# Optimization experiments

Measured on AMD Instinct MI355X. Metric: run time of the kernel, lower is better.

The kernel has to match this reference:

```python
"""Hybrid autoregressive decoder trunk: DEPTH layers with parallel head groups (Hymba-style).

Each layer: RMSNorm -> ONE combined input projection whose columns are partitioned into
  (a) MoBA block-sparse causal attention group (6 heads x 64, NoPE),
  (b) Mamba-2 SSD group (6 heads x 64, 2 B/C groups, state 128, causal depthwise conv on x/B/C,
      chunked scan, SiLU gate + gated RMSNorm),
  (c) multi-scale causal pooling group (4 channel groups x 64, trailing windows 2/4/8/16),
-> concatenation over head groups -> ONE output projection -> residual add,
then RMSNorm -> dense SwiGLU FFN -> residual add. A final RMSNorm closes the trunk.

Inputs: x (BATCH, SEQ, D_MODEL) float32 plus per-layer parameters stacked on a leading DEPTH axis.
Output: (BATCH, SEQ, D_MODEL).
"""
import math
import jax, jax.numpy as jnp
from jax import lax

D_MODEL = 1024
BATCH = 8
SEQ = 2048
DEPTH = 4

ATTN_HEADS = 6
ATTN_HEAD_DIM = 64
ATTN_WIDTH = ATTN_HEADS * ATTN_HEAD_DIM
MOBA_BLOCK = 256
MOBA_TOPK = 3
MOBA_QUERY_CHUNK = 64
SSD_HEADS = 6
SSD_HEAD_DIM = 64
SSD_WIDTH = SSD_HEADS * SSD_HEAD_DIM
SSD_GROUPS = 2
SSD_STATE = 128
SSD_CONV = 4
SSD_CHUNK = 128
XBC_WIDTH = SSD_WIDTH + 2 * SSD_GROUPS * SSD_STATE
POOL_WINDOWS = (2, 4, 8, 16)
POOL_GROUPS = len(POOL_WINDOWS)
POOL_GROUP_DIM = 64
POOL_WIDTH = POOL_GROUPS * POOL_GROUP_DIM
MIX_WIDTH = ATTN_WIDTH + SSD_WIDTH + POOL_WIDTH
IN_PROJ_WIDTH = 3 * ATTN_WIDTH + SSD_WIDTH + XBC_WIDTH + SSD_HEADS + POOL_WIDTH
FFN_HIDDEN = ((8 * D_MODEL // 3 + 255) // 256) * 256
NORM_EPS = 1e-6
NEG_INF = -1e30


def rmsnorm(x, g):
    xf = x.astype(jnp.float32)
    xf = xf * lax.rsqrt(jnp.mean(xf * xf, axis=-1, keepdims=True) + NORM_EPS)
    return xf.astype(x.dtype) * g


def causal_depthwise_conv(x, w, b):
    k_width, ch = w.shape
    y = lax.conv_general_dilated(
        x, w[:, None, :], window_strides=(1,), padding=[(k_width - 1, 0)],
        dimension_numbers=('NWC', 'WIO', 'NWC'), feature_group_count=ch)
    return y + b


def moba_attention(q, k, v):
    bsz, n_heads, seq, hd = q.shape
    n_blocks = -(-seq // MOBA_BLOCK)
    pad = n_blocks * MOBA_BLOCK - seq
    k_p = jnp.pad(k, ((0, 0), (0, 0), (0, pad), (0, 0)))
    v_p = jnp.pad(v, ((0, 0), (0, 0), (0, pad), (0, 0)))
    k_blocks = k_p.reshape(bsz, n_heads, n_blocks, MOBA_BLOCK, hd)
    v_blocks = v_p.reshape(bsz, n_heads, n_blocks, MOBA_BLOCK, hd)
    k_mean = jnp.mean(k_blocks, axis=3)
    n_sel = min(MOBA_TOPK, n_blocks)
    scale = hd ** -0.5
    b_idx = jnp.arange(bsz)[:, None, None, None]
    h_idx = jnp.arange(n_heads)[None, :, None, None]
    block_ids = jnp.arange(n_blocks)

    def query_chunk(c):
        q0 = c * MOBA_QUERY_CHUNK
        qc = lax.dynamic_slice_in_dim(q, q0, MOBA_QUERY_CHUNK, axis=2)
        blk = q0 // MOBA_BLOCK
        gate = jnp.einsum('bhqd,bhnd->bhqn', qc, k_mean).astype(jnp.float32)
        gate = jnp.where(block_ids < blk, gate, NEG_INF)
        _, idx = lax.top_k(gate, n_sel)
        valid = jnp.arange(n_sel) < blk
        k_sel = k_blocks[b_idx, h_idx, idx]
        v_sel = v_blocks[b_idx, h_idx, idx]
        s_sel = jnp.einsum('bhqd,bhqnkd->bhqnk', qc, k_sel).astype(jnp.float32) * scale
        s_sel = jnp.where(valid[:, None], s_sel, NEG_INF)
        s_sel = s_sel.reshape(bsz, n_heads, MOBA_QUERY_CHUNK, n_sel * MOBA_BLOCK)
        k_own = lax.dynamic_index_in_dim(k_blocks, blk, axis=2, keepdims=False)
        v_own = lax.dynamic_index_in_dim(v_blocks, blk, axis=2, keepdims=False)
        s_own = jnp.einsum('bhqd,bhkd->bhqk', qc, k_own).astype(jnp.float32) * scale
        q_pos = q0 + jnp.arange(MOBA_QUERY_CHUNK)
        k_pos = blk * MOBA_BLOCK + jnp.arange(MOBA_BLOCK)
        s_own = jnp.where(k_pos[None, :] <= q_pos[:, None], s_own, NEG_INF)
        p = jax.nn.softmax(jnp.concatenate([s_sel, s_own], axis=-1), axis=-1).astype(v.dtype)
        p_sel = p[..., :n_sel * MOBA_BLOCK].reshape(bsz, n_heads, MOBA_QUERY_CHUNK, n_sel, MOBA_BLOCK)
        p_own = p[..., n_sel * MOBA_BLOCK:]
        return (jnp.einsum('bhqnk,bhqnkd->bhqd', p_sel, v_sel)
                + jnp.einsum('bhqk,bhkd->bhqd', p_own, v_own))

    out = lax.map(query_chunk, jnp.arange(seq // MOBA_QUERY_CHUNK))
    return out.transpose(1, 0, 3, 2, 4).reshape(bsz, seq, n_heads * hd)


def ssd_mixer(xbc, z, dt_raw, conv_w, conv_b, dt_bias, a_log, d_skip, norm_w):
    bsz, seq, _ = xbc.shape
    n_chunks = seq // SSD_CHUNK
    rep = SSD_HEADS // SSD_GROUPS
    xbc = jax.nn.silu(causal_depthwise_conv(xbc, conv_w, conv_b)).astype(jnp.float32)
    xs, b_in, c_in = jnp.split(xbc, [SSD_WIDTH, SSD_WIDTH + SSD_GROUPS * SSD_STATE], axis=-1)
    x_h = xs.reshape(bsz, seq, SSD_HEADS, SSD_HEAD_DIM)
    b_h = jnp.repeat(b_in.reshape(bsz, seq, SSD_GROUPS, SSD_STATE), rep, axis=2)
    c_h = jnp.repeat(c_in.reshape(bsz, seq, SSD_GROUPS, SSD_STATE), rep, axis=2)
    dt = jax.nn.softplus(dt_raw.astype(jnp.float32) + dt_bias.astype(jnp.float32))
    a = -jnp.exp(a_log.astype(jnp.float32))

    def chunks(t):
        return t.reshape((bsz, n_chunks, SSD_CHUNK) + t.shape[2:])

    xdt = chunks(x_h * dt[..., None])
    b_c, c_c = chunks(b_h), chunks(c_h)
    a_cum = jnp.cumsum(chunks(dt * a).transpose(0, 3, 1, 2), axis=-1)
    causal = jnp.tril(jnp.ones((SSD_CHUNK, SSD_CHUNK), dtype=bool))
    decay = jnp.exp(jnp.where(causal, a_cum[..., :, None] - a_cum[..., None, :], -jnp.inf))
    y_diag = jnp.einsum('bclhn,bcshn,bhcls,bcshp->bclhp', c_c, b_c, decay, xdt)
    decay_to_end = jnp.exp(a_cum[..., -1:] - a_cum)
    states = jnp.einsum('bclhn,bhcl,bclhp->bchpn', b_c, decay_to_end, xdt)
    chunk_decay = jnp.exp(a_cum[..., -1])

    def step(h, inp):
        st, d = inp
        return h * d[..., None, None] + st, h

    _, prev = lax.scan(step, jnp.zeros_like(states[:, 0]),
                       (states.transpose(1, 0, 2, 3, 4), chunk_decay.transpose(2, 0, 1)))
    prev = prev.transpose(1, 0, 2, 3, 4)
    y_off = jnp.einsum('bclhn,bchpn,bhcl->bclhp', c_c, prev, jnp.exp(a_cum))
    y = (y_diag + y_off).reshape(bsz, seq, SSD_HEADS, SSD_HEAD_DIM) + x_h * d_skip.astype(jnp.float32)[:, None]
    y = y.reshape(bsz, seq, SSD_WIDTH) * jax.nn.silu(z.astype(jnp.float32))
    yg = y.reshape(bsz, seq, SSD_GROUPS, SSD_WIDTH // SSD_GROUPS)
    yg = yg * lax.rsqrt(jnp.mean(yg * yg, axis=-1, keepdims=True) + NORM_EPS)
    return (yg.reshape(bsz, seq, SSD_WIDTH) * norm_w.astype(jnp.float32)).astype(z.dtype)


def pool_mixer(p, pool_w, pool_scale):
    bsz, seq, _ = p.shape
    pg = p.astype(jnp.float32).reshape(bsz, seq, POOL_GROUPS, POOL_GROUP_DIM)
    csum = jnp.concatenate([jnp.zeros_like(pg[:, :1]), jnp.cumsum(pg, axis=1)], axis=1)
    t = jnp.arange(seq)[:, None]
    win = jnp.asarray(POOL_WINDOWS, dtype=jnp.int32)[None, :]
    start = jnp.maximum(t + 1 - win, 0)
    lower = csum[:, start, jnp.arange(POOL_GROUPS)[None, :], :]
    count = jnp.minimum(t + 1, win).astype(jnp.float32)
    mean = (csum[:, 1:] - lower) / count[None, :, :, None]
    mixed = jnp.einsum('bsgc,gcd->bsgd', mean - pg, pool_w.astype(jnp.float32))
    return (mixed.reshape(bsz, seq, POOL_WIDTH) * pool_scale.astype(jnp.float32)).astype(p.dtype)


def hybrid_layer(x, norm_mix, w_in, conv_w, conv_b, dt_bias, a_log, d_skip, ssd_norm,
                 pool_w, pool_scale, w_out, norm_ffn, w_gate_up, w_down):
    bsz, seq, _ = x.shape
    h = rmsnorm(x, norm_mix)
    u = h @ w_in
    sizes = (ATTN_WIDTH, ATTN_WIDTH, ATTN_WIDTH, SSD_WIDTH, XBC_WIDTH, SSD_HEADS, POOL_WIDTH)
    offsets = []
    acc = 0
    for s in sizes[:-1]:
        acc += s
        offsets.append(acc)
    q, k, v, z, xbc, dt_raw, p_in = jnp.split(u, offsets, axis=-1)

    def heads(t):
        return t.reshape(bsz, seq, ATTN_HEADS, ATTN_HEAD_DIM).transpose(0, 2, 1, 3)

    y_attn = moba_attention(heads(q), heads(k), heads(v))
    y_ssd = ssd_mixer(xbc, z, dt_raw, conv_w, conv_b, dt_bias, a_log, d_skip, ssd_norm)
    y_pool = pool_mixer(p_in, pool_w, pool_scale)
    x = x + jnp.concatenate([y_attn, y_ssd, y_pool], axis=-1) @ w_out
    h = rmsnorm(x, norm_ffn)
    gate, up = jnp.split(h @ w_gate_up, 2, axis=-1)
    return x + (jax.nn.silu(gate) * up) @ w_down


def setup_inputs(seed: int = 0) -> dict:
    key = jax.random.key(seed)
    ks = jax.random.split(key, 16)
    nrm = jax.random.normal
    dt0 = jnp.exp(jax.random.uniform(ks[5], (DEPTH, SSD_HEADS), minval=math.log(1e-3), maxval=math.log(1e-1)))
    return {
        'x': nrm(ks[0], (BATCH, SEQ, D_MODEL), jnp.float32),
        'norm_mix': 1.0 + 0.05 * nrm(ks[1], (DEPTH, D_MODEL), jnp.float32),
        'w_in': nrm(ks[2], (DEPTH, D_MODEL, IN_PROJ_WIDTH), jnp.float32) * D_MODEL ** -0.5,
        'conv_w': nrm(ks[3], (DEPTH, SSD_CONV, XBC_WIDTH), jnp.float32) * SSD_CONV ** -0.5,
        'conv_b': 0.02 * nrm(ks[4], (DEPTH, XBC_WIDTH), jnp.float32),
        'dt_bias': dt0 + jnp.log(-jnp.expm1(-dt0)),
        'a_log': jnp.log(jax.random.uniform(ks[6], (DEPTH, SSD_HEADS), minval=1.0, maxval=16.0)),
        'd_skip': 1.0 + 0.1 * nrm(ks[7], (DEPTH, SSD_HEADS), jnp.float32),
        'ssd_norm': 1.0 + 0.05 * nrm(ks[8], (DEPTH, SSD_WIDTH), jnp.float32),
        'pool_w': nrm(ks[9], (DEPTH, POOL_GROUPS, POOL_GROUP_DIM, POOL_GROUP_DIM), jnp.float32) * POOL_GROUP_DIM ** -0.5,
        'pool_scale': 1.0 + 0.1 * nrm(ks[10], (DEPTH, POOL_WIDTH), jnp.float32),
        'w_out': nrm(ks[11], (DEPTH, MIX_WIDTH, D_MODEL), jnp.float32) * MIX_WIDTH ** -0.5,
        'norm_ffn': 1.0 + 0.05 * nrm(ks[12], (DEPTH, D_MODEL), jnp.float32),
        'w_gate_up': nrm(ks[13], (DEPTH, D_MODEL, 2 * FFN_HIDDEN), jnp.float32) * D_MODEL ** -0.5,
        'w_down': nrm(ks[14], (DEPTH, FFN_HIDDEN, D_MODEL), jnp.float32) * FFN_HIDDEN ** -0.5,
        'norm_final': 1.0 + 0.05 * nrm(ks[15], (D_MODEL,), jnp.float32),
    }


def reference(x, norm_mix, w_in, conv_w, conv_b, dt_bias, a_log, d_skip, ssd_norm,
              pool_w, pool_scale, w_out, norm_ffn, w_gate_up, w_down, norm_final):
    for l in range(DEPTH):
        x = hybrid_layer(x, norm_mix[l], w_in[l], conv_w[l], conv_b[l], dt_bias[l], a_log[l],
                         d_skip[l], ssd_norm[l], pool_w[l], pool_scale[l], w_out[l],
                         norm_ffn[l], w_gate_up[l], w_down[l])
    return rmsnorm(x, norm_final)
```

## Files before the change

### kernel.hip

```cpp
#include <hip/hip_runtime.h>
#include <hip/hip_cooperative_groups.h>
#include <cstdio>
#include <cstdint>
namespace cg = cooperative_groups;
namespace pg8 {
#define PG8_LAS __attribute__((address_space(3)))
typedef unsigned short bf16_t;
typedef short bf16x8 __attribute__((ext_vector_type(8)));
typedef float f32x4 __attribute__((ext_vector_type(4)));
typedef unsigned u32x4 __attribute__((ext_vector_type(4)));
constexpr int BM = 256, BK = 64, HALF = 128, HTB = HALF * BK * 2  , STAGE_BYTES = 8 * HTB, NXCD = 8, WGM = 8;

__host__ __device__ __forceinline__ int lds_byte(int r, int c) { const int st = (r >> 4) * 2 + (c >> 5), rr = r & 15, cc = c & 31, ob = rr * 64 + cc * 2; return st * 1024 + (ob ^ (((ob >> 9) & 1) << 5)); }
__host__ __device__ __forceinline__ void stage_rc(int b, int& R, int& C) { const int st = b / 1024, sb = b % 1024, swz = sb ^ (((sb >> 9) & 1) << 5); R = (st >> 1) * 16 + swz / 64; C = (st & 1) * 32 + (swz % 64) / 2; }
__host__ __device__ __forceinline__ int perm32(int rho) { const int n = rho >> 4, i = rho & 15; return 8 * (i >> 2) + 4 * n + (i & 3); }

struct Unit { int pm, pn; };
struct Gemm { const bf16_t* A; const bf16_t* Bt; int M, N, K; };

struct StaticOrder {
    int nM, nN, nwg, G, c;
    __host__ __device__ void init(int M, int N, int G_, int c_) { nM = M / BM; nN = N / BM; nwg = nM * nN; G = G_; c = c_; }
    __host__ __device__ bool next(int i, Unit& u) const {
        const long L = (long)i * G + c; if (L >= nwg) return false;
        int wgid = (int)L; { const int q = nwg / NXCD, r = nwg % NXCD, xcd = wgid % NXCD, off = wgid / NXCD; wgid = (xcd < r ? xcd * (q + 1) : r * (q + 1) + (xcd - r) * q) + off; }
        const int nig = WGM * nN, gid = wgid / nig, fm = gid * WGM, gsz = (nM - fm) < WGM ? (nM - fm) : WGM;
        u.pm = fm + ((wgid % nig) % gsz); u.pn = (wgid % nig) / gsz; return true;
    }
    __device__ __forceinline__ void a_ready(const Unit&) const {}
    __device__ __forceinline__ void done(const Unit&) const {}
};

__device__ __forceinline__ unsigned cvt_pk_bf16(float lo, float hi) { unsigned r; asm volatile("v_cvt_pk_bf16_f32 %0, %1, %2" : "=v"(r) : "v"(lo), "v"(hi)); return r; }
struct EpiStoreBf16 {
    static constexpr bool PERM = true, AFTER_DRAIN = false;
    bf16_t* O; int ldc;
    __device__ __forceinline__ void operator()(const f32x4 (&acc)[2][2][4][2], const Unit& u, int wr, int wc, int fr, int fq) const {
        const int row0 = u.pm * BM + wr * 64 + fr; const int col0 = u.pn * BM + wc * 32 + 8 * fq;
#pragma unroll
        for (int ai = 0; ai < 2; ++ai)
#pragma unroll
            for (int m = 0; m < 4; ++m) { bf16_t* rowp = O + (size_t)(row0 + ai * HALF + m * 16) * ldc + col0;
#pragma unroll
                for (int bj = 0; bj < 2; ++bj) { const f32x4 v0 = acc[ai][bj][m][0], v1 = acc[ai][bj][m][1];
                    u32x4 w; w.x = cvt_pk_bf16(v0[0], v0[1]); w.y = cvt_pk_bf16(v0[2], v0[3]); w.z = cvt_pk_bf16(v1[0], v1[1]); w.w = cvt_pk_bf16(v1[2], v1[3]);
                    *(u32x4*)(rowp + bj * HALF) = w; } }
    }
};
struct EpiResidual {
    static constexpr bool PERM = true, AFTER_DRAIN = false;
    const float* R; float* X; int ld;
    __device__ __forceinline__ void operator()(const f32x4 (&acc)[2][2][4][2], const Unit& u, int wr, int wc, int fr, int fq) const {
        const int row0 = u.pm * BM + wr * 64 + fr; const int col0 = u.pn * BM + wc * 32 + 8 * fq;
#pragma unroll
        for (int ai = 0; ai < 2; ++ai)
#pragma unroll
            for (int m = 0; m < 4; ++m) { const size_t off = (size_t)(row0 + ai * HALF + m * 16) * ld + col0;
#pragma unroll
                for (int bj = 0; bj < 2; ++bj) {
                    const f32x4 r0 = *(const f32x4*)(R + off + bj * HALF), r1 = *(const f32x4*)(R + off + bj * HALF + 4);
                    *(f32x4*)(X + off + bj * HALF) = r0 + acc[ai][bj][m][0]; *(f32x4*)(X + off + bj * HALF + 4) = r1 + acc[ai][bj][m][1]; } __builtin_amdgcn_sched_barrier(0); }
    }
};
__device__ __forceinline__ float silu_f(float g) { return g * __builtin_amdgcn_rcpf(1.f + __expf(-g)); }
struct EpiSwiGLU {
    static constexpr bool PERM = true, AFTER_DRAIN = false;
    bf16_t* O; int ldc;
    __device__ __forceinline__ void operator()(const f32x4 (&acc)[2][2][4][2], const Unit& u, int wr, int wc, int fr, int fq) const {
        const int row0 = u.pm * BM + wr * 64 + fr; const int col0 = u.pn * HALF + wc * 32 + 8 * fq;
#pragma unroll
        for (int ai = 0; ai < 2; ++ai)
#pragma unroll
            for (int m = 0; m < 4; ++m) { bf16_t* rowp = O + (size_t)(row0 + ai * HALF + m * 16) * ldc + col0;
                const f32x4 g0 = acc[ai][0][m][0], g1 = acc[ai][0][m][1], u0 = acc[ai][1][m][0], u1 = acc[ai][1][m][1];
                u32x4 w; w.x = cvt_pk_bf16(silu_f(g0[0]) * u0[0], silu_f(g0[1]) * u0[1]); w.y = cvt_pk_bf16(silu_f(g0[2]) * u0[2], silu_f(g0[3]) * u0[3]);
                w.z = cvt_pk_bf16(silu_f(g1[0]) * u1[0], silu_f(g1[1]) * u1[1]); w.w = cvt_pk_bf16(silu_f(g1[2]) * u1[2], silu_f(g1[3]) * u1[3]);
                *(u32x4*)rowp = w; __builtin_amdgcn_sched_barrier(0); }
    }
};
template <class Epi, class Sched, bool ALIGN_EPI = false, bool SP2 = false>
__device__ __forceinline__ void gemm_phase(PG8_LAS unsigned char* lds, const Gemm g, const Sched& S, const Epi& E, const int tid) {
    const int wid = __builtin_amdgcn_readfirstlane(tid >> 6), lane = tid & 63, wr = wid >> 2, wc = wid & 3, fr = lane & 15, fq = lane >> 4;
    const int K = g.K, nt = K / BK;
    unsigned voffA[2], voffB[2];
#pragma unroll
    for (int i = 0; i < 2; ++i) { int R, C; stage_rc(tid * 16 + i * 8192, R, C); const int Rb = Epi::PERM ? ((R & ~31) + perm32(R & 31)) : R;
        voffA[i] = (unsigned)(R * K + C) * 2u; voffB[i] = (unsigned)(Rb * K + C) * 2u; }
    const size_t kstep = (size_t)(BK * 2);
    const size_t hstep = (size_t)HALF * K * 2;
    const size_t tstep = 2 * hstep;
    const unsigned ldsw = (unsigned)wid * 1024u;
    const int aoff = lds_byte(wr * 64 + fr, fq * 8), boff = lds_byte(wc * 32 + fr, fq * 8);
#define PG8_SA(b, h) (((b) * 2 + (h)) * HTB)
#define PG8_SB(b, h) ((4 + (b) * 2 + (h)) * HTB)
#define PG8_STAGE(bufoff, gbase, voff) do { _Pragma("unroll") for (int _i = 0; _i < 2; ++_i) \
        __builtin_amdgcn_global_load_lds((const unsigned*)((const char*)(gbase) + (voff)[_i]), (PG8_LAS unsigned*)(lds + (bufoff) + ldsw + _i * 8192), 16, 0, 0); } while (0)
#define PG8_LDA(dst, b, h) do { _Pragma("unroll") for (int m = 0; m < 4; ++m) _Pragma("unroll") for (int k = 0; k < 2; ++k) dst[m][k] = *(const PG8_LAS bf16x8*)(lds + PG8_SA(b, h) + aoff + m * 2048 + k * 1024); } while (0)
#define PG8_LDB(dst, b, h) do { _Pragma("unroll") for (int n = 0; n < 2; ++n) _Pragma("unroll") for (int k = 0; k < 2; ++k) dst[n][k] = *(const PG8_LAS bf16x8*)(lds + PG8_SB(b, h) + boff + n * 2048 + k * 1024); } while (0)
#define PG8_MMA(ai, bj, At, Bt) do { __builtin_amdgcn_s_setprio(1); _Pragma("unroll") for (int m = 0; m < 4; ++m) _Pragma("unroll") for (int n = 0; n < 2; ++n) _Pragma("unroll") for (int k = 0; k < 2; ++k) \
        acc[ai][bj][m][n] = __builtin_amdgcn_mfma_f32_16x16x32_bf16(Bt[n][k], At[m][k], acc[ai][bj][m][n], 0, 0, 0); __builtin_amdgcn_s_setprio(0); } while (0)
#define PG8_WAIT_V(n) asm volatile("s_waitcnt vmcnt(" #n ")" ::: "memory")
#define PG8_WAIT_L(n) asm volatile("s_waitcnt lgkmcnt(" #n ")" ::: "memory")
#define PG8_BAR __builtin_amdgcn_s_barrier()
#define PG8_SCHED __builtin_amdgcn_sched_barrier(0)
    Unit cur, nxt; int ui = 0;
    if (!S.next(0, cur)) return;
    f32x4 acc[2][2][4][2];
#pragma unroll
    for (int a = 0; a < 2; ++a)
#pragma unroll
        for (int b = 0; b < 2; ++b)
#pragma unroll
            for (int m = 0; m < 4; ++m)
#pragma unroll
                for (int n = 0; n < 2; ++n) acc[a][b][m][n] = (f32x4){0.f, 0.f, 0.f, 0.f};
    bf16x8 At[4][2], B0[2][2], B1[2][2];
    const char* cA = (const char*)g.A + (size_t)cur.pm * tstep; const char* cB = (const char*)g.Bt + (size_t)cur.pn * tstep;
    S.a_ready(cur);
    if constexpr (SP2) {
        PG8_STAGE(PG8_SB(0, 0), cB, voffB); PG8_STAGE(PG8_SB(0, 1), cB + hstep, voffB); PG8_STAGE(PG8_SA(0, 0), cA, voffA); PG8_STAGE(PG8_SA(0, 1), cA + hstep, voffA);
        if (wr == 1) PG8_BAR;
        PG8_WAIT_V(2); PG8_BAR;
        PG8_STAGE(PG8_SB(1, 0), cB + kstep, voffB); PG8_STAGE(PG8_SA(1, 0), cA + kstep, voffA); PG8_STAGE(PG8_SB(1, 1), cB + hstep + kstep, voffB);
        PG8_WAIT_V(6); PG8_BAR;
    } else {
        PG8_STAGE(PG8_SB(0, 0), cB, voffB); PG8_STAGE(PG8_SA(0, 0), cA, voffA); PG8_STAGE(PG8_SB(0, 1), cB + hstep, voffB); PG8_STAGE(PG8_SA(0, 1), cA + hstep, voffA);
        if (wr == 1) PG8_BAR;
        PG8_WAIT_V(4); PG8_BAR;
        PG8_STAGE(PG8_SB(1, 0), cB + kstep, voffB); PG8_STAGE(PG8_SA(1, 0), cA + kstep, voffA); PG8_STAGE(PG8_SB(1, 1), cB + hstep + kstep, voffB);
        PG8_WAIT_V(6); PG8_BAR;
    }
    for (;;) {
        const bool has_next = S.next(ui + 1, nxt);
        const char* nA = has_next ? (const char*)g.A + (size_t)nxt.pm * tstep : cA; const char* nB = has_next ? (const char*)g.Bt + (size_t)nxt.pn * tstep : cB;
        for (int t = 0; t < nt; t += 2) {
            const bool last = (t == nt - 2);
            const char* a1 = cA + (size_t)(t + 1) * kstep;
            const char* a2 = last ? nA : cA + (size_t)(t + 2) * kstep; const char* b2 = last ? nB : cB + (size_t)(t + 2) * kstep;
            const char* a3 = a2 + kstep; const char* b3 = b2 + kstep;
            if (last && has_next) S.a_ready(nxt);
            if constexpr (SP2) {
            PG8_LDB(B0, 0, 0); PG8_LDB(B1, 0, 1); PG8_SCHED; PG8_LDA(At, 0, 0); PG8_STAGE(PG8_SA(1, 1), a1 + hstep, voffA);
            PG8_WAIT_V(8); PG8_WAIT_L(0); PG8_BAR; PG8_MMA(0, 0, At, B0); PG8_MMA(0, 1, At, B1); PG8_BAR; PG8_SCHED;
            PG8_LDA(At, 0, 1); PG8_STAGE(PG8_SB(0, 0), b2, voffB); PG8_STAGE(PG8_SB(0, 1), b2 + hstep, voffB); PG8_STAGE(PG8_SA(0, 0), a2, voffA);
            PG8_WAIT_V(8); PG8_WAIT_L(0); PG8_BAR; PG8_MMA(1, 0, At, B0); PG8_MMA(1, 1, At, B1); PG8_BAR; PG8_SCHED;
            PG8_LDB(B0, 1, 0); PG8_LDB(B1, 1, 1); PG8_SCHED; PG8_LDA(At, 1, 0); PG8_STAGE(PG8_SA(0, 1), a2 + hstep, voffA);
            PG8_WAIT_V(8); PG8_WAIT_L(0); PG8_BAR; PG8_MMA(0, 0, At, B0); PG8_MMA(0, 1, At, B1); PG8_BAR; PG8_SCHED;
            PG8_LDA(At, 1, 1); PG8_STAGE(PG8_SB(1, 0), b3, voffB); PG8_STAGE(PG8_SB(1, 1), b3 + hstep, voffB); PG8_STAGE(PG8_SA(1, 0), a3, voffA);
            PG8_WAIT_V(8); PG8_WAIT_L(0); PG8_BAR; PG8_MMA(1, 0, At, B0); PG8_MMA(1, 1, At, B1); PG8_BAR; PG8_SCHED;
            } else {
            PG8_LDB(B0, 0, 0); PG8_SCHED; PG8_LDA(At, 0, 0); PG8_STAGE(PG8_SA(1, 1), a1 + hstep, voffA);
            PG8_WAIT_L(8); PG8_BAR; PG8_WAIT_L(0); PG8_MMA(0, 0, At, B0); PG8_BAR; PG8_SCHED;
            PG8_LDB(B1, 0, 1); PG8_STAGE(PG8_SB(0, 0), b2, voffB);
            PG8_BAR; PG8_WAIT_L(0); PG8_MMA(0, 1, At, B1); PG8_BAR;
            PG8_LDA(At, 0, 1); PG8_STAGE(PG8_SA(0, 0), a2, voffA);
            PG8_BAR; PG8_WAIT_L(0); PG8_MMA(1, 0, At, B0); PG8_BAR; PG8_SCHED;
            PG8_STAGE(PG8_SB(0, 1), b2 + hstep, voffB);
            PG8_WAIT_V(6); PG8_BAR; PG8_MMA(1, 1, At, B1); PG8_BAR;
            PG8_LDB(B0, 1, 0); PG8_SCHED; PG8_LDA(At, 1, 0); PG8_STAGE(PG8_SA(0, 1), a2 + hstep, voffA);
            PG8_WAIT_L(8); PG8_BAR; PG8_WAIT_L(0); PG8_MMA(0, 0, At, B0); PG8_BAR; PG8_SCHED;
            PG8_LDB(B1, 1, 1); PG8_STAGE(PG8_SB(1, 0), b3, voffB);
            PG8_BAR; PG8_WAIT_L(0); PG8_MMA(0, 1, At, B1); PG8_BAR;
            PG8_LDA(At, 1, 1); PG8_STAGE(PG8_SA(1, 0), a3, voffA);
            PG8_BAR; PG8_WAIT_L(0); PG8_MMA(1, 0, At, B0); PG8_BAR; PG8_SCHED;
            PG8_STAGE(PG8_SB(1, 1), b3 + hstep, voffB);
            PG8_WAIT_V(6); PG8_BAR; PG8_MMA(1, 1, At, B1); PG8_BAR;
            }
        }
        if constexpr (ALIGN_EPI) { if (wr == 0) PG8_BAR; }
        if constexpr (!Epi::AFTER_DRAIN) { E(acc, cur, wr, wc, fr, fq); S.done(cur); }
        if (!has_next) break;
#pragma unroll
        for (int a = 0; a < 2; ++a)
#pragma unroll
            for (int b = 0; b < 2; ++b)
#pragma unroll
                for (int m = 0; m < 4; ++m)
#pragma unroll
                    for (int n = 0; n < 2; ++n) acc[a][b][m][n] = (f32x4){0.f, 0.f, 0.f, 0.f};
        cur = nxt; cA = nA; cB = nB; ++ui;
        if constexpr (ALIGN_EPI) { if (wr == 1) PG8_BAR; }
    }
    PG8_WAIT_V(0);
    if constexpr (!ALIGN_EPI) { if (wr == 0) PG8_BAR; }
    PG8_BAR;
    if constexpr (Epi::AFTER_DRAIN) { E.fused(acc, cur, wr, wc, fr, fq, lds, wid, lane); S.done(cur); }
#undef PG8_SA
#undef PG8_SB
#undef PG8_STAGE
#undef PG8_LDA
#undef PG8_LDB
#undef PG8_MMA
#undef PG8_WAIT_V
#undef PG8_WAIT_L
#undef PG8_BAR
#undef PG8_SCHED
}
}

#define LAS __attribute__((address_space(3)))
typedef unsigned short bf16;
typedef unsigned v4u __attribute__((ext_vector_type(4)));
typedef unsigned v2u __attribute__((ext_vector_type(2)));
typedef float f32x4 __attribute__((ext_vector_type(4)));
constexpr int BATCH = 8, SEQ = 2048, T = BATCH * SEQ, D = 1024, DEPTH = 4;
constexpr int INW = 2694, NIN = 2816, FF = 2816, NGU = 5632;
constexpr int UQ = 0, UK = 384, UV = 768, UZ = 1152, UXS = 1536, UP = 2432;
constexpr int XBC = 896;
constexpr float EPS = 1e-6f;
constexpr size_t MiB = 1u << 20;
constexpr size_t WS_CTL = 0;
constexpr size_t WS_WIN = 1 * MiB, WS_WOUT = 23 * MiB, WS_WGU = 31 * MiB, WS_WD = 75 * MiB;
constexpr size_t WS_DTW = 97 * MiB, WS_PWT = WS_DTW + 128 * 1024, WS_KM = WS_DTW + 256 * 1024, WS_CD = WS_DTW + 512 * 1024;
constexpr size_t WS_DT = 98 * MiB, WS_H = 99 * MiB, WS_U = 131 * MiB, WS_ST = 219 * MiB, WS_PREV = 243 * MiB, WS_END = 255 * MiB;
constexpr int LDS_BYTES = 147456;
#ifndef NAIVE_ATTN
#define NAIVE_ATTN 0
#endif
#ifndef NAIVE_SSD
#define NAIVE_SSD 0
#endif
#ifndef NAIVE_POOL
#define NAIVE_POOL 0
#endif
#ifndef DUP_S
#define DUP_S 0
#endif
#ifndef SYNC_REP
#define SYNC_REP 1
#endif
#ifndef DUP_MIX
#define DUP_MIX 0
#endif
constexpr int NPH = 9;
constexpr int N_PHASES = 2 + DEPTH * NPH;

__device__ __forceinline__ float bf2f(unsigned short u) { return __builtin_bit_cast(float, (unsigned)u << 16); }
__device__ __forceinline__ unsigned f2bf(float f) { unsigned u = __builtin_bit_cast(unsigned, f); return (u + 0x7fffu + ((u >> 16) & 1u)) >> 16; }
__device__ __forceinline__ unsigned pk2(float lo, float hi) { return f2bf(lo) | (f2bf(hi) << 16); }
#define SWZ_XOR(v, m) __builtin_bit_cast(float, __builtin_amdgcn_ds_swizzle(__builtin_bit_cast(int, (v)), ((m) << 10) | 0x1f))
__device__ __forceinline__ float half_sum(float v) { v += SWZ_XOR(v, 1); v += SWZ_XOR(v, 2); v += SWZ_XOR(v, 4); v += SWZ_XOR(v, 8); v += SWZ_XOR(v, 16); return v; }
__device__ __forceinline__ float wave_sum(float v) {
    v = half_sum(v);
    return __builtin_bit_cast(float, __builtin_amdgcn_readlane(__builtin_bit_cast(int, v), 0)) + __builtin_bit_cast(float, __builtin_amdgcn_readlane(__builtin_bit_cast(int, v), 32));
}
__device__ __forceinline__ float wave_max(float v) {
    v = fmaxf(v, SWZ_XOR(v, 1)); v = fmaxf(v, SWZ_XOR(v, 2)); v = fmaxf(v, SWZ_XOR(v, 4)); v = fmaxf(v, SWZ_XOR(v, 8)); v = fmaxf(v, SWZ_XOR(v, 16));
    return fmaxf(__builtin_bit_cast(float, __builtin_amdgcn_readlane(__builtin_bit_cast(int, v), 0)), __builtin_bit_cast(float, __builtin_amdgcn_readlane(__builtin_bit_cast(int, v), 32)));
}
__device__ __forceinline__ float silu(float g) { return g / (1.f + __expf(-g)); }

struct Params { const float* in[16]; float* out; unsigned char* ws; int ph_lo, ph_hi; };
enum { I_X = 0, I_NMIX, I_WIN, I_CONVW, I_CONVB, I_DTB, I_ALOG, I_DSKIP, I_SSDN, I_POOLW, I_POOLS, I_WOUT, I_NFFN, I_WGU, I_WD, I_NFIN };

__device__ __forceinline__ void transpose_item(const float* W, int srcN, int c0, int k0, bf16* WT, int dstK, int n0, LAS float* scr, int lane) {
    if (c0 >= 0) {
#pragma unroll 8
        for (int i = 0; i < 32; ++i) { const int kk = 2 * i + (lane >> 5); scr[kk * 33 + (lane & 31)] = W[(size_t)(k0 + kk) * srcN + c0 + (lane & 31)]; }
    }
    asm volatile("s_waitcnt lgkmcnt(0)" ::: "memory");
    const int c = lane & 7;
#pragma unroll
    for (int j = 0; j < 4; ++j) { const int n = (lane >> 3) + 8 * j; const LAS float* s = scr + (8 * c) * 33 + n;
        v4u o = {0u, 0u, 0u, 0u};
        if (c0 >= 0) { o.x = pk2(s[0 * 33], s[1 * 33]); o.y = pk2(s[2 * 33], s[3 * 33]); o.z = pk2(s[4 * 33], s[5 * 33]); o.w = pk2(s[6 * 33], s[7 * 33]); }
        *(v4u*)(WT + (size_t)(n0 + n) * dstK + k0 + 8 * c) = o; }
    asm volatile("s_waitcnt lgkmcnt(0)" ::: "memory");
}
__device__ __forceinline__ void phase_prologue(const Params& P, LAS unsigned char* lds, int bid, int G, int tid, int wid, int lane) {
    LAS float* scr = (LAS float*)lds + wid * (64 * 33);
    const int gw = bid * 8 + wid, nw = G * 8;
    for (int it = gw; it < DEPTH * 6144; it += nw) {
        const int l = it / 6144; int r = it % 6144;
        if (r < 1408) { const int nb = r >> 4, kb = r & 15, n0 = nb * 32; const int c0 = n0 < 2432 ? n0 : (n0 < 2688 ? n0 + 6 : -1);
            transpose_item(P.in[I_WIN] + (size_t)l * D * INW, INW, c0, kb * 64, (bf16*)(P.ws + WS_WIN) + (size_t)l * NIN * D, D, n0, scr, lane); }
        else if (r < 1920) { r -= 1408; const int nb = r >> 4, kb = r & 15;
            transpose_item(P.in[I_WOUT] + (size_t)l * D * D, D, nb * 32, kb * 64, (bf16*)(P.ws + WS_WOUT) + (size_t)l * D * D, D, nb * 32, scr, lane); }
        else if (r < 4736) { r -= 1920; const int nb = r >> 4, kb = r & 15, n0 = nb * 32, pn = n0 >> 8, rr = n0 & 255; const int c0 = rr < 128 ? 128 * pn + rr : FF + 128 * pn + (rr - 128);
            transpose_item(P.in[I_WGU] + (size_t)l * D * NGU, NGU, c0, kb * 64, (bf16*)(P.ws + WS_WGU) + (size_t)l * NGU * D, D, n0, scr, lane); }
        else { r -= 4736; const int nb = r / 44, kb = r % 44;
            transpose_item(P.in[I_WD] + (size_t)l * FF * D, D, nb * 32, kb * 64, (bf16*)(P.ws + WS_WD) + (size_t)l * D * FF, FF, nb * 32, scr, lane); }
    }
    const int gt = bid * 512 + tid, nt = G * 512;
    float* dtw = (float*)(P.ws + WS_DTW);
    for (int i = gt; i < DEPTH * 8 * D; i += nt) { const int l = i / (8 * D), j = (i / D) & 7, k = i % D; dtw[i] = j < 6 ? P.in[I_WIN][((size_t)l * D + k) * INW + 2432 + j] : 0.f; }
    bf16* pwt = (bf16*)(P.ws + WS_PWT);
    for (int i = gt; i < DEPTH * 4 * 64 * 64; i += nt) { const int lg = i >> 12, d = (i >> 6) & 63, c = i & 63; pwt[i] = (bf16)f2bf(P.in[I_POOLW][(lg * 64 + c) * 64 + d]); }
}

__device__ __forceinline__ void phase_norm(const Params& P, int l, int mode, int bid, int G, int wid, int lane) {
    const float* X = (mode == 0 && l == 0) ? P.in[I_X] : P.out;
    const float* g = mode == 0 ? P.in[I_NMIX] + l * D : (mode == 1 ? P.in[I_NFFN] + l * D : P.in[I_NFIN]);
    bf16* H = (bf16*)(P.ws + WS_H);
    const float* dtw = (const float*)(P.ws + WS_DTW) + (size_t)l * 8 * D;
    float* DT = (float*)(P.ws + WS_DT);
    f32x4 gv[4];
#pragma unroll
    for (int j = 0; j < 4; ++j) gv[j] = *(const f32x4*)(g + 4 * lane + 256 * j);
    for (int row = bid * 8 + wid; row < T; row += G * 8) {
        const float* xr = X + (size_t)row * D + 4 * lane;
        f32x4 v[4]; float s = 0.f;
#pragma unroll
        for (int j = 0; j < 4; ++j) { v[j] = *(const f32x4*)(xr + 256 * j); s += (v[j].x * v[j].x + v[j].y * v[j].y) + (v[j].z * v[j].z + v[j].w * v[j].w); }
        const float rstd = rsqrtf(wave_sum(s) * (1.f / D) + EPS);
#pragma unroll
        for (int j = 0; j < 4; ++j) v[j] = (v[j] * rstd) * gv[j];
        if (mode == 2) {
#pragma unroll
            for (int j = 0; j < 4; ++j) *(f32x4*)(P.out + (size_t)row * D + 4 * lane + 256 * j) = v[j];
        } else {
            v2u* o8 = (v2u*)(H + (size_t)row * D + 4 * lane);
#pragma unroll
            for (int j = 0; j < 4; ++j) { v2u o; o.x = pk2(v[j].x, v[j].y); o.y = pk2(v[j].z, v[j].w); o8[64 * j] = o; }
            if (mode == 0) {
                float mine = 0.f;
#pragma unroll
                for (int q = 0; q < 6; ++q) { float a = 0.f;
#pragma unroll
                    for (int j = 0; j < 4; ++j) { const f32x4 w = *(const f32x4*)(dtw + q * D + 4 * lane + 256 * j); a += (v[j].x * w.x + v[j].y * w.y) + (v[j].z * w.z + v[j].w * w.w); }
                    a = wave_sum(a); if (lane == q) mine = a; }
                if (lane < 6) { const float z = mine + P.in[I_DTB][l * 6 + lane]; DT[(size_t)row * 8 + lane] = fmaxf(z, 0.f) + log1pf(__expf(-fabsf(z))); }
            }
        }
    }
}
__device__ __forceinline__ void naive_kmean(const Params& P, int bid, int tid) {
    const bf16* U = (const bf16*)(P.ws + WS_U); float* KM = (float*)(P.ws + WS_KM);
    const int i = bid * 512 + tid;
    if (i < BATCH * 6 * 8 * 64) { const int d = i & 63, j = (i >> 6) & 7, bh = i >> 9, b = bh / 6, h = bh % 6;
        float s = 0.f; for (int r = 0; r < 256; ++r) s += bf2f(U[(size_t)(b * SEQ + j * 256 + r) * NIN + UK + h * 64 + d]);
        KM[i] = s * (1.f / 256.f); }
}
__device__ __forceinline__ void naive_attn_query(const Params& P, int qi, int lane) {
    const bf16* U = (const bf16*)(P.ws + WS_U); const float* KM = (const float*)(P.ws + WS_KM); bf16* MIX = (bf16*)(P.ws + WS_H);
    const int t = qi & 2047, bh = qi >> 11, b = bh / 6, h = bh % 6, blk = t >> 8;
    float q[64];
    { const v4u* qp = (const v4u*)(U + (size_t)(b * SEQ + t) * NIN + UQ + h * 64);
#pragma unroll
      for (int c = 0; c < 8; ++c) { const v4u w = qp[c]; q[8*c] = bf2f(w.x & 0xffff); q[8*c+1] = bf2f(w.x >> 16); q[8*c+2] = bf2f(w.y & 0xffff); q[8*c+3] = bf2f(w.y >> 16);
          q[8*c+4] = bf2f(w.z & 0xffff); q[8*c+5] = bf2f(w.z >> 16); q[8*c+6] = bf2f(w.w & 0xffff); q[8*c+7] = bf2f(w.w >> 16); } }
    unsigned sel = 0;
    if (blk <= 3) sel = (1u << blk) - 1u;
    else {
        float gate[8];
        const float qd = bf2f(U[(size_t)(b * SEQ + t) * NIN + UQ + h * 64 + lane]);
#pragma unroll
        for (int j = 0; j < 8; ++j) { const float g = wave_sum(qd * KM[((size_t)bh * 8 + j) * 64 + lane]); gate[j] = j < blk ? g : -3e38f; }
#pragma unroll
        for (int r = 0; r < 3; ++r) { int best = 0; float bv = -3.4e38f;
#pragma unroll
            for (int j = 0; j < 8; ++j) { const bool ok = !((sel >> j) & 1u) && gate[j] > bv; bv = ok ? gate[j] : bv; best = ok ? j : best; }
            sel |= 1u << best; }
    }
#pragma unroll 1
    for (int dh = 0; dh < 2; ++dh) {
        float m = -1e30f, lsum = 0.f, o[32];
#pragma unroll
        for (int d = 0; d < 32; ++d) o[d] = 0.f;
        for (int jb = 0; jb <= blk; ++jb) {
            const bool own = jb == blk;
            if (!own && !((sel >> jb) & 1u)) continue;
            const int kend = own ? (t & 255) + 1 : 256;
            for (int kk = lane; kk < kend; kk += 64) {
                const v4u* kp = (const v4u*)(U + (size_t)(b * SEQ + jb * 256 + kk) * NIN + UK + h * 64);
                float s = 0.f;
#pragma unroll
                for (int c = 0; c < 8; ++c) { const v4u w = kp[c];
                    s += q[8*c] * bf2f(w.x & 0xffff) + q[8*c+1] * bf2f(w.x >> 16) + q[8*c+2] * bf2f(w.y & 0xffff) + q[8*c+3] * bf2f(w.y >> 16)
                       + q[8*c+4] * bf2f(w.z & 0xffff) + q[8*c+5] * bf2f(w.z >> 16) + q[8*c+6] * bf2f(w.w & 0xffff) + q[8*c+7] * bf2f(w.w >> 16); }
                s *= 0.125f;
                const float mn = fmaxf(m, s), a = __expf(m - mn), p = __expf(s - mn);
                lsum = lsum * a + p; m = mn;
                const v4u* vp = (const v4u*)((const bf16*)kp + 384 + dh * 32);
#pragma unroll
                for (int c = 0; c < 4; ++c) { const v4u w = vp[c];
                    o[8*c] = o[8*c] * a + p * bf2f(w.x & 0xffff); o[8*c+1] = o[8*c+1] * a + p * bf2f(w.x >> 16); o[8*c+2] = o[8*c+2] * a + p * bf2f(w.y & 0xffff); o[8*c+3] = o[8*c+3] * a + p * bf2f(w.y >> 16);
                    o[8*c+4] = o[8*c+4] * a + p * bf2f(w.z & 0xffff); o[8*c+5] = o[8*c+5] * a + p * bf2f(w.z >> 16); o[8*c+6] = o[8*c+6] * a + p * bf2f(w.w & 0xffff); o[8*c+7] = o[8*c+7] * a + p * bf2f(w.w >> 16); }
            }
        }
        const float M = wave_max(m), sc = __expf(m - M);
        const float L = wave_sum(lsum * sc);
        float outv = 0.f;
#pragma unroll
        for (int d = 0; d < 32; ++d) { const float s = wave_sum(o[d] * sc); outv = lane == d ? s : outv; }
        if (lane < 32) MIX[(size_t)(b * SEQ + t) * D + h * 64 + dh * 32 + lane] = (bf16)f2bf(outv / L);
    }
}
__device__ __forceinline__ void naive_ssd(const Params& P, int l, int bh, LAS unsigned char* lds, int tid) {
    const bf16* U = (const bf16*)(P.ws + WS_U); const float* DT = (const float*)(P.ws + WS_DT); float* YT = (float*)(P.ws + WS_ST);
    const int b = bh / 6, h = bh % 6, g = h / 3;
    LAS float* xs = (LAS float*)lds; LAS float* Bs = xs + 32 * 64; LAS float* Cs = Bs + 32 * 128; LAS float* dts = Cs + 32 * 128; LAS float* dAs = dts + 32;
    const float a = -__expf(P.in[I_ALOG][l * 6 + h]), Dk = P.in[I_DSKIP][l * 6 + h];
    const float* cw = P.in[I_CONVW] + (size_t)l * 4 * XBC; const float* cb = P.in[I_CONVB] + (size_t)l * XBC;
    const int p = tid >> 3, ns = (tid & 7) * 16;
    float hst[16];
#pragma unroll
    for (int i = 0; i < 16; ++i) hst[i] = 0.f;
    for (int t0 = 0; t0 < SEQ; t0 += 32) {
        __syncthreads();
        for (int idx = tid; idx < 32 * 320; idx += 512) {
            const int tt = idx / 320, c = idx % 320;
            const int ch = c < 64 ? h * 64 + c : (c < 192 ? 384 + g * 128 + (c - 64) : 640 + g * 128 + (c - 192));
            float acc = cb[ch];
#pragma unroll
            for (int k = 0; k < 4; ++k) { const int ts = t0 + tt - 3 + k; if (ts >= 0) acc += cw[k * XBC + ch] * bf2f(U[(size_t)(b * SEQ + ts) * NIN + UXS + ch]); }
            const float v = silu(acc);
            if (c < 64) xs[tt * 64 + c] = v; else if (c < 192) Bs[tt * 128 + c - 64] = v; else Cs[tt * 128 + c - 192] = v;
        }
        if (tid < 32) { const float dt = DT[(size_t)(b * SEQ + t0 + tid) * 8 + h]; dts[tid] = dt; dAs[tid] = __expf(dt * a); }
        __syncthreads();
        for (int tt = 0; tt < 32; ++tt) {
            const float xv = xs[tt * 64 + p], dA = dAs[tt], coef = dts[tt] * xv;
            float y = 0.f;
#pragma unroll
            for (int i = 0; i < 16; ++i) { hst[i] = hst[i] * dA + coef * Bs[tt * 128 + ns + i]; y += hst[i] * Cs[tt * 128 + ns + i]; }
            y += SWZ_XOR(y, 1); y += SWZ_XOR(y, 2); y += SWZ_XOR(y, 4);
            if ((tid & 7) == 0) { const size_t row = (size_t)(b * SEQ + t0 + tt);
                const float z = bf2f(U[row * NIN + UZ + h * 64 + p]);
                YT[row * 384 + h * 64 + p] = (y + Dk * xv) * silu(z); }
        }
    }
}
__device__ __forceinline__ void naive_ssd_norm(const Params& P, int l, int bid, int G, int wid, int lane) {
    const float* YT = (const float*)(P.ws + WS_ST); bf16* MIX = (bf16*)(P.ws + WS_H);
    for (int it = bid * 8 + wid; it < T * 2; it += G * 8) {
        const int row = it >> 1, g = it & 1;
        const float* y = YT + (size_t)row * 384 + g * 192;
        const float v0 = y[lane], v1 = y[lane + 64], v2 = y[lane + 128];
        const float r = rsqrtf(wave_sum(v0 * v0 + v1 * v1 + v2 * v2) * (1.f / 192.f) + EPS);
        const float* nw = P.in[I_SSDN] + l * 384 + g * 192;
        bf16* o = MIX + (size_t)row * D + 384 + g * 192;
        o[lane] = (bf16)f2bf(v0 * r * nw[lane]); o[lane + 64] = (bf16)f2bf(v1 * r * nw[lane + 64]); o[lane + 128] = (bf16)f2bf(v2 * r * nw[lane + 128]);
    }
}
__device__ __forceinline__ void naive_pool(const Params& P, int l, int item, LAS unsigned char* lds, int tid) {
    const bf16* U = (const bf16*)(P.ws + WS_U); bf16* MIX = (bf16*)(P.ws + WS_H);
    LAS float* diff = (LAS float*)lds;
    const int tok0 = item * 8;
    __syncthreads();
    for (int idx = tid; idx < 8 * 256; idx += 512) { const int tt = idx >> 8, c = idx & 255, g = c >> 6, W = 2 << g; const int row = tok0 + tt, pos = row & (SEQ - 1);
        const int cnt = pos + 1 < W ? pos + 1 : W; float s = 0.f;
        for (int i = 0; i < cnt; ++i) s += bf2f(U[(size_t)(row - i) * NIN + UP + c]);
        diff[idx] = s / (float)cnt - bf2f(U[(size_t)row * NIN + UP + c]); }
    __syncthreads();
    for (int idx = tid; idx < 8 * 256; idx += 512) { const int tt = idx >> 8, dc = idx & 255, g = dc >> 6, dd = dc & 63;
        const float* w = P.in[I_POOLW] + ((size_t)(l * 4 + g) * 64) * 64 + dd; float acc = 0.f;
        for (int c = 0; c < 64; ++c) acc += diff[tt * 256 + g * 64 + c] * w[c * 64];
        MIX[(size_t)(tok0 + tt) * D + 768 + dc] = (bf16)f2bf(acc * P.in[I_POOLS][l * 256 + dc]); }
}
typedef float f32x16 __attribute__((ext_vector_type(16)));
typedef short s16x8 __attribute__((ext_vector_type(8)));
typedef short s16x4 __attribute__((ext_vector_type(4)));
typedef short v4i16_t __attribute__((ext_vector_type(4)));
#define MFMA32(a, b, c) __builtin_amdgcn_mfma_f32_32x32x16_bf16((a), (b), (c), 0, 0, 0)
__device__ __forceinline__ s16x4 lds_tr(LAS const unsigned char* p) { return __builtin_bit_cast(s16x4, __builtin_amdgcn_ds_read_tr16_b64_v4i16((LAS v4i16_t*)p)); }
__device__ __forceinline__ float xhalf_sum(float v) { float a = v, b = v; asm volatile("s_nop 1\n\tv_permlane32_swap_b32 %0, %1" : "+v"(a), "+v"(b)); return a + b; }
__device__ __forceinline__ float xhalf_max(float v) { float a = v, b = v; asm volatile("s_nop 1\n\tv_permlane32_swap_b32 %0, %1" : "+v"(a), "+v"(b)); return fmaxf(a, b); }
typedef float f32x2_t __attribute__((ext_vector_type(2)));
typedef __bf16 bf16x2_t __attribute__((ext_vector_type(2)));
__device__ __forceinline__ unsigned cvtpk(float lo, float hi) { const f32x2_t v = {lo, hi}; const bf16x2_t b = __builtin_convertvector(v, bf16x2_t); return __builtin_bit_cast(unsigned, b); }
constexpr int AT_KS = 144;
constexpr int AT_BLK = 256 * AT_KS;
constexpr int AT_K0 = 0, AT_V0 = AT_BLK, AT_KM = 2 * AT_BLK, AT_PART = AT_KM + 8 * 64 * 4;
__device__ __forceinline__ void attn_unit(const Params& P, int b, int h, int blk, LAS unsigned char* lds, int tid, int wid, int lane) {
    const bf16* U = (const bf16*)(P.ws + WS_U); bf16* MIX = (bf16*)(P.ws + WS_H);
    const int r = lane & 31, hh = lane >> 5;
    const size_t row0 = (size_t)b * SEQ;
    LAS float* KM = (LAS float*)(lds + AT_KM);
    const int ldrow = tid >> 3, ldch = tid & 7;
    const bf16* kvbase = U + (row0 + ldrow) * NIN + UK + h * 64 + ldch * 8;
    const int ldoff = ldrow * AT_KS + ldch * 16;
    auto blk_key0 = [&](int i) { return i == 0 ? blk * 256 : (i - 1) * 256; };
    v4u kreg[4], vreg[4];
#define AT_LOAD(i) do { const bf16* p_ = kvbase + (size_t)blk_key0(i) * NIN; _Pragma("unroll") for (int j_ = 0; j_ < 4; ++j_) { kreg[j_] = *(const v4u*)(p_ + (size_t)(64 * j_) * NIN); vreg[j_] = *(const v4u*)(p_ + (size_t)(64 * j_) * NIN + 384); } } while (0)
#define AT_STORE() do { _Pragma("unroll") for (int j_ = 0; j_ < 4; ++j_) { *(LAS v4u*)(lds + AT_K0 + 64 * j_ * AT_KS + ldoff) = kreg[j_]; *(LAS v4u*)(lds + AT_V0 + 64 * j_ * AT_KS + ldoff) = vreg[j_]; } } while (0)
    AT_LOAD(0);
    __syncthreads();
    if (blk >= 4) {
        LAS float* part = (LAS float*)(lds + AT_PART);
        const int d2 = tid & 31, kg = tid >> 5;
        for (int j = 0; j < blk; ++j) {
            const unsigned* kp = (const unsigned*)(U + (row0 + j * 256 + kg * 16) * NIN + UK + h * 64) + d2;
            float s0 = 0.f, s1 = 0.f;
#pragma unroll
            for (int i = 0; i < 16; ++i) { const unsigned w = kp[(size_t)i * (NIN / 2)]; s0 += bf2f(w & 0xffff); s1 += bf2f(w >> 16); }
            part[(j * 16 + kg) * 64 + 2 * d2] = s0; part[(j * 16 + kg) * 64 + 2 * d2 + 1] = s1;
        }
        __syncthreads();
        if (tid < blk * 64) { const int j = tid >> 6, d = tid & 63; float s = 0.f;
#pragma unroll
            for (int k = 0; k < 16; ++k) s += part[(j * 16 + k) * 64 + d];
            KM[j * 64 + d] = s * (1.f / 256.f); }
    }
    AT_STORE();
    __syncthreads();
    const int qrow = blk * 256 + wid * 32 + r;
    s16x8 qf[4];
    { const v4u* qp = (const v4u*)(U + (row0 + qrow) * NIN + UQ + h * 64 + 8 * hh);
#pragma unroll
      for (int s = 0; s < 4; ++s) qf[s] = __builtin_bit_cast(s16x8, qp[2 * s]); }
    unsigned sel = (1u << blk) - 1u;
    if (blk >= 4) {
        float gate[8];
#pragma unroll
        for (int j = 0; j < 8; ++j) gate[j] = -3e38f;
#pragma unroll
        for (int j = 0; j < 7; ++j) if (j < blk) { float g = 0.f;
#pragma unroll
            for (int s = 0; s < 4; ++s) {
                const f32x4 k0 = *(LAS const f32x4*)(KM + j * 64 + 16 * s + 8 * hh), k1 = *(LAS const f32x4*)(KM + j * 64 + 16 * s + 8 * hh + 4);
                g += bf2f((unsigned short)qf[s][0]) * k0.x + bf2f((unsigned short)qf[s][1]) * k0.y + bf2f((unsigned short)qf[s][2]) * k0.z + bf2f((unsigned short)qf[s][3]) * k0.w
                   + bf2f((unsigned short)qf[s][4]) * k1.x + bf2f((unsigned short)qf[s][5]) * k1.y + bf2f((unsigned short)qf[s][6]) * k1.z + bf2f((unsigned short)qf[s][7]) * k1.w; }
            gate[j] = xhalf_sum(g); }
        sel = 0u;
#pragma unroll
        for (int t = 0; t < 3; ++t) { int best = 0; float bv = -3.4e38f;
#pragma unroll
            for (int j = 0; j < 8; ++j) { const bool ok = !((sel >> j) & 1u) && gate[j] > bv; bv = ok ? gate[j] : bv; best = ok ? j : best; }
            sel |= 1u << best; }
    }
    f32x16 o0, o1;
#pragma unroll
    for (int i = 0; i < 16; ++i) { o0[i] = 0.f; o1[i] = 0.f; }
    float m = -1e30f, lsum = 0.f;
    const float SC = 0.125f * 1.44269504088896f;
    const int i16 = lane & 15, b16 = (lane >> 4) & 1;
    const int troff = (i16 >> 2) * AT_KS + (16 * b16) * 2 + 8 * (i16 & 3);
    const int qpos = 32 * wid + r;
    for (int bi = 0; bi <= blk; ++bi) {
        if (bi < blk) AT_LOAD(bi + 1);
        const int jpast = bi - 1;
        const bool lane_on = (bi == 0) || ((sel >> jpast) & 1u);
        const bool need_blk = (bi == 0) || (__builtin_amdgcn_ballot_w64(lane_on) != 0ull);
        if (need_blk) {
            const int nt = bi == 0 ? ((32 * wid + 31) >> 6) + 1 : 4;
            for (int kt = 0; kt < nt; ++kt) {
                LAS const unsigned char* Kt = lds + AT_K0 + kt * 64 * AT_KS; LAS const unsigned char* Vt = lds + AT_V0 + kt * 64 * AT_KS;
                f32x16 sA, sB;
#pragma unroll
                for (int e = 0; e < 16; ++e) { sA[e] = 0.f; sB[e] = 0.f; }
#pragma unroll
                for (int s = 0; s < 4; ++s) {
                    const s16x8 ka = *(LAS const s16x8*)(Kt + r * AT_KS + 32 * s + 16 * hh);
                    const s16x8 kb = *(LAS const s16x8*)(Kt + (32 + r) * AT_KS + 32 * s + 16 * hh);
                    sA = MFMA32(ka, qf[s], sA); sB = MFMA32(kb, qf[s], sB);
                }
                if (bi == 0 && kt == nt - 1) {
#pragma unroll
                    for (int e = 0; e < 16; ++e) { const int kr = (e & 3) + 8 * (e >> 2) + 4 * hh;
                        if (64 * kt + kr > qpos) sA[e] = -3e38f; if (64 * kt + 32 + kr > qpos) sB[e] = -3e38f; }
                }
                float mx = fmaxf(sA[0], sB[0]);
#pragma unroll
                for (int e = 1; e < 16; ++e) mx = fmaxf(mx, fmaxf(sA[e], sB[e]));
                mx = lane_on ? mx * SC : -1e30f;
                mx = xhalf_max(mx);
                const float mn = fmaxf(m, mx);
                const float nb = lane_on ? -mn : -3e38f;
                if (__builtin_amdgcn_ballot_w64(mn > m) != 0ull) {
                    const float alpha = __builtin_amdgcn_exp2f(m - mn);
                    lsum *= alpha;
#pragma unroll
                    for (int e = 0; e < 16; ++e) { o0[e] *= alpha; o1[e] *= alpha; }
                    m = mn;
                }
                float ps = 0.f;
#pragma unroll
                for (int e = 0; e < 16; ++e) { sA[e] = __builtin_amdgcn_exp2f(__builtin_fmaf(sA[e], SC, nb)); sB[e] = __builtin_amdgcn_exp2f(__builtin_fmaf(sB[e], SC, nb)); ps += sA[e] + sB[e]; }
                lsum += ps;
#pragma unroll
                for (int sub = 0; sub < 2; ++sub)
#pragma unroll
                    for (int s2 = 0; s2 < 2; ++s2) {
                        s16x8 pb;
#pragma unroll
                        for (int jj = 0; jj < 8; jj += 2) { const float x0 = sub ? sB[8 * s2 + jj] : sA[8 * s2 + jj], x1 = sub ? sB[8 * s2 + jj + 1] : sA[8 * s2 + jj + 1];
                            const unsigned w = cvtpk(x0, x1); pb[jj] = (short)(w & 0xffff); pb[jj + 1] = (short)(w >> 16); }
                        const int klo = 32 * sub + 16 * s2 + 4 * hh;
#pragma unroll
                        for (int db = 0; db < 2; ++db) {
                            const s16x4 lo = lds_tr(Vt + klo * AT_KS + troff + 64 * db), hi = lds_tr(Vt + (klo + 8) * AT_KS + troff + 64 * db);
                            const s16x8 va = __builtin_shufflevector(lo, hi, 0, 1, 2, 3, 4, 5, 6, 7);
                            if (db == 0) o0 = MFMA32(va, pb, o0); else o1 = MFMA32(va, pb, o1);
                        }
                    }
            }
        }
        if (bi < blk) { __syncthreads(); AT_STORE(); __syncthreads(); }
    }
#undef AT_LOAD
#undef AT_STORE
    const float inv = 1.f / xhalf_sum(lsum);
    bf16* orow = MIX + (row0 + qrow) * D + h * 64 + 4 * hh;
#pragma unroll
    for (int g = 0; g < 4; ++g) {
        v2u w0, w1;
        w0.x = pk2(o0[4 * g] * inv, o0[4 * g + 1] * inv); w0.y = pk2(o0[4 * g + 2] * inv, o0[4 * g + 3] * inv);
        w1.x = pk2(o1[4 * g] * inv, o1[4 * g + 1] * inv); w1.y = pk2(o1[4 * g + 2] * inv, o1[4 * g + 3] * inv);
        *(v2u*)(orow + 8 * g) = w0; *(v2u*)(orow + 32 + 8 * g) = w1;
    }
}
constexpr int SX_S = 400, SB_S = 272;
constexpr int S_X = 0, S_B = 51200, S_C = 86016, S_PREV = 120832, S_DT = 138240, S_AC = S_DT + 1536, S_DA = S_AC + 1536;
__device__ __forceinline__ int crow16(int i, int hh) { return (i & 3) + 8 * (i >> 2) + 4 * hh; }
template <bool PHASE_A>
__device__ __forceinline__ void ssd_stage(const Params& P, int l, int b, int c, int g, LAS unsigned char* lds, int tid) {
    const bf16* U = (const bf16*)(P.ws + WS_U); const float* DT = (const float*)(P.ws + WS_DT);
    const float* alog = P.in[I_ALOG]; const float* convw = P.in[I_CONVW]; const float* convb = P.in[I_CONVB];
    asm volatile("" : "+s"(alog), "+s"(convw), "+s"(convb));
    const size_t row0 = (size_t)b * SEQ + c * 128;
    LAS float* dts = (LAS float*)(lds + S_DT); LAS float* acs = (LAS float*)(lds + S_AC); LAS float* das = (LAS float*)(lds + S_DA);
    if (tid < 384) { const int hh3 = tid >> 7, li = tid & 127, h = 3 * g + hh3; const float dt = DT[(row0 + li) * 8 + h]; dts[tid] = dt; das[tid] = dt * -__expf(alog[l * 6 + h]); }
    __syncthreads();
    if (tid < 384) { const int hh3 = tid >> 7, li = tid & 127; float s = 0.f; for (int i = 0; i <= li; ++i) s += das[hh3 * 128 + i]; acs[tid] = s; }
    __syncthreads();
    const int cc = tid & 63, tg = tid >> 6;
    if (cc < (PHASE_A ? 40 : 56)) {
        const int ch = cc < 24 ? g * 192 + cc * 8 : (cc < 40 ? 384 + g * 128 + (cc - 24) * 8 : 640 + g * 128 + (cc - 40) * 8);
        const float* cw = convw + (size_t)l * 4 * XBC + ch; const float* cb = convb + (size_t)l * XBC + ch;
        float w[4][8], bias[8], xw[3][8];
#pragma unroll
        for (int k = 0; k < 4; ++k) { const f32x4 a = *(const f32x4*)(cw + k * XBC), d = *(const f32x4*)(cw + k * XBC + 4);
            w[k][0] = a.x; w[k][1] = a.y; w[k][2] = a.z; w[k][3] = a.w; w[k][4] = d.x; w[k][5] = d.y; w[k][6] = d.z; w[k][7] = d.w; }
        { const f32x4 a = *(const f32x4*)cb, d = *(const f32x4*)(cb + 4); bias[0] = a.x; bias[1] = a.y; bias[2] = a.z; bias[3] = a.w; bias[4] = d.x; bias[5] = d.y; bias[6] = d.z; bias[7] = d.w; }
        const bf16* src = U + (row0 + tg * 16) * NIN + UXS + ch;
        const bool has_prev = !(c == 0 && tg == 0);
#pragma unroll
        for (int k = 0; k < 3; ++k) { v4u q = {0u, 0u, 0u, 0u}; if (has_prev) q = *(const v4u*)(src - (size_t)(3 - k) * NIN);
            xw[k][0] = bf2f(q.x & 0xffff); xw[k][1] = bf2f(q.x >> 16); xw[k][2] = bf2f(q.y & 0xffff); xw[k][3] = bf2f(q.y >> 16);
            xw[k][4] = bf2f(q.z & 0xffff); xw[k][5] = bf2f(q.z >> 16); xw[k][6] = bf2f(q.w & 0xffff); xw[k][7] = bf2f(q.w >> 16); }
        const int hh3 = cc >> 3;
        const float ac_end = acs[(cc < 24 ? hh3 : 0) * 128 + 127];
        LAS unsigned char* dst = lds + (cc < 24 ? S_X + cc * 16 : (cc < 40 ? S_B + (cc - 24) * 16 : S_C + (cc - 40) * 16));
        const int dstride = cc < 24 ? SX_S : SB_S;
#pragma unroll
        for (int t = 0; t < 16; ++t) {
            const v4u q = *(const v4u*)(src + (size_t)t * NIN);
            float cur[8] = {bf2f(q.x & 0xffff), bf2f(q.x >> 16), bf2f(q.y & 0xffff), bf2f(q.y >> 16), bf2f(q.z & 0xffff), bf2f(q.z >> 16), bf2f(q.w & 0xffff), bf2f(q.w >> 16)};
            const int tok = tg * 16 + t;
            float sc = 1.f;
            if (PHASE_A && cc < 24) sc = dts[hh3 * 128 + tok] * __expf(ac_end - acs[hh3 * 128 + tok]);
            float o[8];
#pragma unroll
            for (int j = 0; j < 8; ++j) { const float a = bias[j] + w[0][j] * xw[0][j] + w[1][j] * xw[1][j] + w[2][j] * xw[2][j] + w[3][j] * cur[j]; o[j] = silu(a) * sc;
                xw[0][j] = xw[1][j]; xw[1][j] = xw[2][j]; xw[2][j] = cur[j]; }
            v4u pk; pk.x = pk2(o[0], o[1]); pk.y = pk2(o[2], o[3]); pk.z = pk2(o[4], o[5]); pk.w = pk2(o[6], o[7]);
            *(LAS v4u*)(dst + tok * dstride) = pk;
        }
    }
    __syncthreads();
}
__device__ __forceinline__ void ssd_unit_a(const Params& P, int l, int b, int c, int g, LAS unsigned char* lds, int tid, int wid, int lane) {
    __syncthreads();
    ssd_stage<true>(P, l, b, c, g, lds, tid);
    LAS float* acs = (LAS float*)(lds + S_AC);
    if (tid < 3) ((float*)(P.ws + WS_CD))[(b * 16 + c) * 6 + 3 * g + tid] = __expf(acs[tid * 128 + 127]);
    const int r = lane & 31, hh = lane >> 5, nt = wid & 3, pt = wid >> 2, i16 = lane & 15, b16 = (lane >> 4) & 1;
    const int troffB = (i16 >> 2) * SB_S + (32 * nt + 16 * b16) * 2 + 8 * (i16 & 3);
    s16x8 bfr[8];
#pragma unroll
    for (int s = 0; s < 8; ++s) { const int k0 = 16 * s + 8 * hh;
        const s16x4 lo = lds_tr(lds + S_B + k0 * SB_S + troffB), hi = lds_tr(lds + S_B + (k0 + 4) * SB_S + troffB);
        bfr[s] = __builtin_shufflevector(lo, hi, 0, 1, 2, 3, 4, 5, 6, 7); }
    float* ST = (float*)(P.ws + WS_ST);
#pragma unroll
    for (int hh3 = 0; hh3 < 3; ++hh3) {
        const int troffX = (i16 >> 2) * SX_S + (hh3 * 64 + 32 * pt + 16 * b16) * 2 + 8 * (i16 & 3);
        f32x16 acc;
#pragma unroll
        for (int e = 0; e < 16; ++e) acc[e] = 0.f;
#pragma unroll
        for (int s = 0; s < 8; ++s) { const int k0 = 16 * s + 8 * hh;
            const s16x4 lo = lds_tr(lds + S_X + k0 * SX_S + troffX), hi = lds_tr(lds + S_X + (k0 + 4) * SX_S + troffX);
            const s16x8 xa = __builtin_shufflevector(lo, hi, 0, 1, 2, 3, 4, 5, 6, 7);
            acc = MFMA32(xa, bfr[s], acc); }
        float* S = ST + ((size_t)((b * 16 + c) * 6 + 3 * g + hh3)) * 8192;
#pragma unroll
        for (int e = 0; e < 16; ++e) S[(32 * pt + crow16(e, hh)) * 128 + 32 * nt + r] = acc[e];
    }
}
__device__ __forceinline__ void ssd_scan(const Params& P, int bid, int G, int tid) {
    const float* ST = (const float*)(P.ws + WS_ST); const float* CD = (const float*)(P.ws + WS_CD); bf16* PV = (bf16*)(P.ws + WS_PREV);
    for (int it = bid * 512 + tid; it < BATCH * 6 * 2048; it += G * 512) {
        const int bh = it >> 11, e4 = (it & 2047) * 4, b = bh / 6, h = bh % 6;
        f32x4 sv[15]; float dv[15];
#pragma unroll
        for (int c = 0; c < 15; ++c) { sv[c] = *(const f32x4*)(ST + ((size_t)((b * 16 + c) * 6 + h)) * 8192 + e4); dv[c] = CD[(b * 16 + c) * 6 + h]; }
        f32x4 acc = {0.f, 0.f, 0.f, 0.f};
#pragma unroll
        for (int c = 0; c < 16; ++c) {
            v2u w; w.x = pk2(acc.x, acc.y); w.y = pk2(acc.z, acc.w);
            *(v2u*)(PV + ((size_t)((b * 16 + c) * 6 + h)) * 8192 + e4) = w;
            if (c < 15) acc = acc * dv[c] + sv[c];
        }
    }
}
__device__ __forceinline__ void ssd_unit_b(const Params& P, int l, int b, int c, int g, LAS unsigned char* lds, int tid, int wid, int lane) {
    const float* dskip = P.in[I_DSKIP]; const float* ssdn = P.in[I_SSDN];
    asm volatile("" : "+s"(dskip), "+s"(ssdn));
    __syncthreads();
    ssd_stage<false>(P, l, b, c, g, lds, tid);
    const bf16* U = (const bf16*)(P.ws + WS_U); bf16* MIX = (bf16*)(P.ws + WS_H);
    const bf16* PV = (const bf16*)(P.ws + WS_PREV);
    LAS float* dts = (LAS float*)(lds + S_DT); LAS float* acs = (LAS float*)(lds + S_AC); LAS float* ssb = (LAS float*)(lds + S_DA);
    const size_t row0 = (size_t)b * SEQ + c * 128;
    const int r = lane & 31, hh = lane >> 5, lt = wid & 3, pb = wid >> 2, i16 = lane & 15, b16 = (lane >> 4) & 1;
#define CF(s) (*(LAS const s16x8*)(lds + S_C + (32 * lt + r) * SB_S + (16 * (s) + 8 * hh) * 2))
    f32x16 Y[3];
#pragma unroll
    for (int hh3 = 0; hh3 < 3; ++hh3) {
        const int h = 3 * g + hh3;
        __syncthreads();
        { const v4u* src = (const v4u*)(PV + ((size_t)((b * 16 + c) * 6 + h)) * 8192) + tid;
          const v4u q0 = src[0], q1 = src[512];
          *(LAS v4u*)(lds + S_PREV + (tid >> 4) * SB_S + (tid & 15) * 16) = q0; *(LAS v4u*)(lds + S_PREV + (32 + (tid >> 4)) * SB_S + (tid & 15) * 16) = q1; }
        __syncthreads();
        f32x16 acc;
#pragma unroll
        for (int e = 0; e < 16; ++e) acc[e] = 0.f;
#pragma unroll
        for (int s = 0; s < 8; ++s) { const s16x8 a = *(LAS const s16x8*)(lds + S_PREV + (32 * pb + r) * SB_S + (16 * s + 8 * hh) * 2); acc = MFMA32(a, CF(s), acc); }
        const float el = __expf(acs[hh3 * 128 + 32 * lt + r]);
#pragma unroll
        for (int e = 0; e < 16; ++e) Y[hh3][e] = acc[e] * el;
    }
    for (int st = 0; st <= lt; ++st) {
        f32x16 Gt;
#pragma unroll
        for (int e = 0; e < 16; ++e) Gt[e] = 0.f;
#pragma unroll
        for (int s = 0; s < 8; ++s) { const s16x8 a = *(LAS const s16x8*)(lds + S_B + (32 * st + r) * SB_S + (16 * s + 8 * hh) * 2); Gt = MFMA32(a, CF(s), Gt); }
#pragma unroll
        for (int hh3 = 0; hh3 < 3; ++hh3) {
            const float acl = acs[hh3 * 128 + 32 * lt + r];
            const int troffX = (i16 >> 2) * SX_S + (hh3 * 64 + 32 * pb + 16 * b16) * 2 + 8 * (i16 & 3);
#pragma unroll
            for (int s2 = 0; s2 < 2; ++s2) {
                s16x8 pbk;
#pragma unroll
                for (int jj = 0; jj < 8; jj += 2) {
                    float mv[2];
#pragma unroll
                    for (int t = 0; t < 2; ++t) { const int e = 8 * s2 + jj + t, kr = crow16(e, hh), stok = 32 * st + kr;
                        const bool valid = (st < lt) || (kr <= r);
                        const float v = Gt[e] * __expf(fminf(acl - acs[hh3 * 128 + stok], 0.f)) * dts[hh3 * 128 + stok];
                        mv[t] = valid ? v : 0.f; }
                    const unsigned w = pk2(mv[0], mv[1]); pbk[jj] = (short)(w & 0xffff); pbk[jj + 1] = (short)(w >> 16); }
                const int klo = 32 * st + 16 * s2 + 4 * hh;
                const s16x4 lo = lds_tr(lds + S_X + klo * SX_S + troffX), hi = lds_tr(lds + S_X + (klo + 8) * SX_S + troffX);
                const s16x8 xa = __builtin_shufflevector(lo, hi, 0, 1, 2, 3, 4, 5, 6, 7);
                Y[hh3] = MFMA32(xa, pbk, Y[hh3]);
                __builtin_amdgcn_sched_barrier(0);
            }
        }
    }
    float ssq = 0.f;
    const size_t grow = row0 + 32 * lt + r;
#pragma unroll
    for (int hh3 = 0; hh3 < 3; ++hh3) { const int h = 3 * g + hh3; const float Dk = dskip[l * 6 + h];
#pragma unroll
        for (int q4 = 0; q4 < 4; ++q4) { const int p0 = 32 * pb + 8 * q4 + 4 * hh;
            const v2u xr = *(LAS const v2u*)(lds + S_X + (32 * lt + r) * SX_S + (hh3 * 64 + p0) * 2);
            const v2u zr = *(const v2u*)(U + grow * NIN + UZ + h * 64 + p0);
            const f32x4 xv = {bf2f(xr.x & 0xffff), bf2f(xr.x >> 16), bf2f(xr.y & 0xffff), bf2f(xr.y >> 16)};
            const f32x4 zv = {bf2f(zr.x & 0xffff), bf2f(zr.x >> 16), bf2f(zr.y & 0xffff), bf2f(zr.y >> 16)};
#pragma unroll
            for (int e = 0; e < 4; ++e) { const float y = (Y[hh3][4 * q4 + e] + Dk * xv[e]) * silu(zv[e]); Y[hh3][4 * q4 + e] = y; ssq += y * y; } } }
    ssq = xhalf_sum(ssq);
    if (hh == 0) ssb[pb * 128 + 32 * lt + r] = ssq;
    __syncthreads();
    const float rs = rsqrtf((ssb[32 * lt + r] + ssb[128 + 32 * lt + r]) * (1.f / 192.f) + EPS);
#pragma unroll
    for (int hh3 = 0; hh3 < 3; ++hh3)
#pragma unroll
        for (int q4 = 0; q4 < 4; ++q4) { const int p0 = 32 * pb + 8 * q4 + 4 * hh, chn = g * 192 + hh3 * 64 + p0;
            const f32x4 nw = *(const f32x4*)(ssdn + l * 384 + chn);
            v2u w; w.x = pk2(Y[hh3][4 * q4] * rs * nw.x, Y[hh3][4 * q4 + 1] * rs * nw.y); w.y = pk2(Y[hh3][4 * q4 + 2] * rs * nw.z, Y[hh3][4 * q4 + 3] * rs * nw.w);
            *(v2u*)(MIX + grow * D + 384 + chn) = w; }
}
constexpr int PL_S = 528;
__device__ __forceinline__ void pool_unit(const Params& P, int l, int unit, LAS unsigned char* lds, int tid, int wid, int lane) {
    const bf16* U = (const bf16*)(P.ws + WS_U); bf16* MIX = (bf16*)(P.ws + WS_H);
    const bf16* pwt = (const bf16*)(P.ws + WS_PWT) + (size_t)l * 4 * 4096;
    const float* pscale = P.in[I_POOLS]; asm volatile("" : "+s"(pscale));
    const size_t row0 = (size_t)unit * 64;
    __syncthreads();
    { const int cc = tid & 31, ts = tid >> 5, g = cc >> 3, W = 2 << g;
      const bf16* src = U + row0 * NIN + UP + cc * 8;
      f32x4 s0 = {0.f, 0.f, 0.f, 0.f}, s1 = s0;
      const int t0 = ts * 4, pos0 = (int)((row0 + t0) & (SEQ - 1));
#pragma unroll
      for (int i = 1; i < 16; ++i) if (i < W && i <= pos0) { const v4u q = *(const v4u*)(src + (ptrdiff_t)(t0 - i) * NIN);
          s0.x += bf2f(q.x & 0xffff); s0.y += bf2f(q.x >> 16); s0.z += bf2f(q.y & 0xffff); s0.w += bf2f(q.y >> 16);
          s1.x += bf2f(q.z & 0xffff); s1.y += bf2f(q.z >> 16); s1.z += bf2f(q.w & 0xffff); s1.w += bf2f(q.w >> 16); }
#pragma unroll
      for (int t = 0; t < 4; ++t) {
          const int tok = t0 + t, pos = pos0 + t;
          const v4u q = *(const v4u*)(src + (size_t)tok * NIN);
          const f32x4 x0 = {bf2f(q.x & 0xffff), bf2f(q.x >> 16), bf2f(q.y & 0xffff), bf2f(q.y >> 16)}, x1 = {bf2f(q.z & 0xffff), bf2f(q.z >> 16), bf2f(q.w & 0xffff), bf2f(q.w >> 16)};
          s0 += x0; s1 += x1;
          if (t > 0 && pos - W >= 0) { const v4u o = *(const v4u*)(src + (ptrdiff_t)(tok - W) * NIN);
              const f32x4 y0 = {bf2f(o.x & 0xffff), bf2f(o.x >> 16), bf2f(o.y & 0xffff), bf2f(o.y >> 16)}, y1 = {bf2f(o.z & 0xffff), bf2f(o.z >> 16), bf2f(o.w & 0xffff), bf2f(o.w >> 16)};
              s0 -= y0; s1 -= y1; }
          const float inv = 1.f / (float)(pos + 1 < W ? pos + 1 : W);
          const f32x4 d0 = s0 * inv - x0, d1 = s1 * inv - x1;
          v4u pk; pk.x = pk2(d0.x, d0.y); pk.y = pk2(d0.z, d0.w); pk.z = pk2(d1.x, d1.y); pk.w = pk2(d1.z, d1.w);
          *(LAS v4u*)(lds + tok * PL_S + cc * 16) = pk;
      } }
    __syncthreads();
    const int r = lane & 31, hh = lane >> 5, g = wid >> 1, dt = wid & 1;
    s16x8 wa[4];
#pragma unroll
    for (int s = 0; s < 4; ++s) wa[s] = __builtin_bit_cast(s16x8, *(const v4u*)(pwt + (size_t)g * 4096 + (32 * dt + r) * 64 + 16 * s + 8 * hh));
#pragma unroll
    for (int tt = 0; tt < 2; ++tt) {
        f32x16 acc;
#pragma unroll
        for (int e = 0; e < 16; ++e) acc[e] = 0.f;
#pragma unroll
        for (int s = 0; s < 4; ++s) { const s16x8 bq = *(LAS const s16x8*)(lds + (32 * tt + r) * PL_S + (g * 64 + 16 * s + 8 * hh) * 2); acc = MFMA32(wa[s], bq, acc); }
        bf16* orow = MIX + (row0 + 32 * tt + r) * D + 768 + g * 64 + 32 * dt + 4 * hh;
#pragma unroll
        for (int q4 = 0; q4 < 4; ++q4) { const f32x4 sc = *(const f32x4*)(pscale + l * 256 + g * 64 + 32 * dt + 4 * hh + 8 * q4);
            v2u w; w.x = pk2(acc[4 * q4] * sc.x, acc[4 * q4 + 1] * sc.y); w.y = pk2(acc[4 * q4 + 2] * sc.z, acc[4 * q4 + 3] * sc.w);
            *(v2u*)(orow + 8 * q4) = w; }
    }
}
#define XB_TMO      128
#define XB_XCNT(j)  (256  + 64 * (j))
#define XB_XSUB(j)  (1280 + 64 * (j))
#define XB_XGEN(j)  (2304 + 64 * (j))
#define XB_TOP      3328
#define XB_TOPGEN   3392
#define XCD_BAR_WORDS 3456
#define XB_SPIN_CAP (1u << 18)

__device__ __forceinline__ unsigned xb_ld(unsigned* p)              { return __hip_atomic_load(p, __ATOMIC_RELAXED, __HIP_MEMORY_SCOPE_AGENT); }
__device__ __forceinline__ unsigned xb_add(unsigned* p, unsigned v) { return __hip_atomic_fetch_add(p, v, __ATOMIC_RELAXED, __HIP_MEMORY_SCOPE_AGENT); }
__device__ __forceinline__ unsigned xb_xcc_id() { return (unsigned)__builtin_amdgcn_s_getreg((3 << 11) | 20) & 0xFu; }
#define XB_SPIN(cond, bar) do { unsigned _sp = 0; while (cond) { __builtin_amdgcn_s_sleep(1); \
    if ((++_sp & 255u) == 0u) { if (xb_ld(&(bar)[XB_TMO])) break; if (_sp > XB_SPIN_CAP) { atomicAdd(&(bar)[XB_TMO], 1u); break; } } } } while (0)

struct XcdBarrier {
    unsigned* bar; unsigned x;
    volatile LAS unsigned* st;
};

__device__ __forceinline__ XcdBarrier xcd_barrier_post(unsigned* bar, volatile LAS unsigned* st, const bool leader) {
    XcdBarrier b; b.bar = bar; b.x = xb_xcc_id(); b.st = st;
    if (leader) (void)xb_add(&bar[XB_XCNT(b.x)], 1u);
    return b;
}
__device__ __forceinline__ void xcd_barrier_complete(unsigned* bar, unsigned x, unsigned& nloc, unsigned& nx) {
    const unsigned G = gridDim.x * gridDim.y * gridDim.z;
    unsigned sum, cnt, mine, sp = 0u;
    for (;;) {
        sum = 0u; cnt = 0u; mine = 0u;
#pragma unroll
        for (unsigned j = 0; j < 16; ++j) { const unsigned c = xb_ld(&bar[XB_XCNT(j)]); sum += c; cnt += (c > 0u) ? 1u : 0u; mine = (j == x) ? c : mine; }
        if (sum == G) break;
        __builtin_amdgcn_s_sleep(1);
        if ((++sp & 255u) == 0u) { if (xb_ld(&bar[XB_TMO])) break; if (sp > XB_SPIN_CAP) { atomicAdd(&bar[XB_TMO], 1u); break; } }
    }
    nloc = mine > 0u ? mine : 1u; nx = cnt > 0u ? cnt : 1u;
}

__device__ __forceinline__ void xcd_barrier(const XcdBarrier& b, const bool leader) {
    asm volatile("s_waitcnt vmcnt(0)" ::: "memory");
    __syncthreads();
    if (leader) {
        unsigned* bar = b.bar;
        __builtin_amdgcn_s_waitcnt(0);
        unsigned nloc = b.st[0], nx = b.st[1];
        if (nloc == 0u) { xcd_barrier_complete(bar, b.x, nloc, nx); b.st[0] = nloc; b.st[1] = nx; }
        const unsigned old = xb_add(&bar[XB_XSUB(b.x)], 1u);
        const unsigned gen = old / nloc;
        if (old + 1u == (gen + 1u) * nloc) {
            __builtin_amdgcn_fence(__ATOMIC_RELEASE, "agent");
            asm volatile("s_waitcnt vmcnt(0)" ::: "memory");
            const unsigned og = xb_add(&bar[XB_TOP], 1u);
            const unsigned tg = og / nx;
            if (og + 1u == (tg + 1u) * nx) xb_add(&bar[XB_TOPGEN], 1u);
            else XB_SPIN(xb_ld(&bar[XB_TOPGEN]) == tg, bar);
            __builtin_amdgcn_fence(__ATOMIC_ACQUIRE, "agent");
            xb_add(&bar[XB_XGEN(b.x)], 1u);
            asm volatile("s_waitcnt vmcnt(0)" ::: "memory");
        } else {
            XB_SPIN(xb_ld(&bar[XB_XGEN(b.x)]) == gen, bar);
            __builtin_amdgcn_fence(__ATOMIC_ACQUIRE, "agent");
            asm volatile("s_waitcnt vmcnt(0)" ::: "memory");
        }
    }
    __syncthreads();
}
constexpr int BAR_LDS_OFF = LDS_BYTES - 16;
constexpr size_t WS_BAR = 65536;
__device__ __forceinline__ bool is_leader(int wid0) { int lane; asm volatile("v_mbcnt_lo_u32_b32 %0, -1, 0\n\tv_mbcnt_hi_u32_b32 %0, -1, %0" : "=v"(lane)); return wid0 == 0 && lane == 0; }
__device__ __forceinline__ void grid_sync(unsigned char* ws, LAS unsigned char* lds, int wid0) {
    XcdBarrier b; b.bar = (unsigned*)(ws + WS_BAR); b.x = xb_xcc_id(); b.st = (volatile LAS unsigned*)(lds + BAR_LDS_OFF);
    xcd_barrier(b, is_leader(wid0));
}
template <int PH> __device__ __forceinline__ void run_phase(const Params& P0, LAS unsigned char* lds, const int wid0) {
    Params P = P0; asm volatile("" : "+s"(P.ws), "+s"(P.out));
#pragma unroll
    for (int i = 0; i < 16; ++i) asm volatile("" : "+s"(P.in[i]));
    int lane_; asm volatile("v_mbcnt_lo_u32_b32 %0, -1, 0\n\tv_mbcnt_hi_u32_b32 %0, -1, %0" : "=v"(lane_));
    int wid_ = wid0; asm volatile("" : "+s"(wid_));
    const int tid = wid_ * 64 + lane_;
    int bid = blockIdx.x, G = gridDim.x; asm volatile("" : "+s"(bid), "+s"(G));
    const int lane = lane_, wid = wid_;
    if constexpr (PH == 0) phase_prologue(P, lds, bid, G, tid, wid, lane);
    else if constexpr (PH == N_PHASES - 1) phase_norm(P, 0, 2, bid, G, wid, lane);
    else {
        constexpr int l = (PH - 1) / NPH, s = (PH - 1) % NPH;
        if constexpr (s == 0) phase_norm(P, l, 0, bid, G, wid, lane);
        else if constexpr (s == 1) { pg8::Gemm g{(const pg8::bf16_t*)(P.ws + WS_H), (const pg8::bf16_t*)(P.ws + WS_WIN) + (size_t)l * NIN * D, T, NIN, D};
            pg8::StaticOrder S; S.init(T, NIN, G, bid); pg8::EpiStoreBf16 E{(pg8::bf16_t*)(P.ws + WS_U), NIN};
            pg8::gemm_phase<pg8::EpiStoreBf16, pg8::StaticOrder, true, true>(lds, g, S, E, tid); }
        else if constexpr (s == 2) {
#if NAIVE_ATTN
            for (int qi = bid * 8 + wid; qi < BATCH * 6 * SEQ; qi += G * 8) naive_attn_query(P, qi, lane);
#else
            if (G == 256) {
                for (int k = 0; k < 2 * (1 + (DUP_MIX & 1)); ++k) { const int u = (k & 1) == 0 ? bid : 383 - bid;
                    if ((k & 1) == 1 && bid >= 128) continue;
                    int t2 = tid; asm volatile("" : "+v"(t2));
                    attn_unit(P, (u % 48) / 6, (u % 48) % 6, 7 - u / 48, lds, t2, wid, t2 & 63); }
            } else for (int u = bid; u < 384; u += G) attn_unit(P, (u % 48) / 6, (u % 48) % 6, 7 - u / 48, lds, tid, wid, lane);
#endif
#if NAIVE_POOL
            for (int it = bid; it < T / 8; it += G) naive_pool(P, l, it, lds, tid);
#else
            for (int rp = 0; rp < 1 + ((DUP_MIX >> 1) & 1); ++rp) for (int u = bid; u < T / 64; u += G) { int t2 = tid; asm volatile("" : "+v"(t2)); pool_unit(P, l, u, lds, t2, wid, t2 & 63); }
#endif
#if NAIVE_SSD
            for (int bh = bid; bh < BATCH * 6; bh += G) naive_ssd(P, l, bh, lds, tid);
#else
            for (int rp = 0; rp < 1 + ((DUP_MIX >> 2) & 1); ++rp) for (int u = bid; u < 256; u += G) if (((u >> 1) & 15) != 15) { int t2 = tid; asm volatile("" : "+v"(t2)); ssd_unit_a(P, l, u >> 5, (u >> 1) & 15, u & 1, lds, t2, wid, t2 & 63); }
#endif
        }
        else if constexpr (s == 3) ssd_scan(P, bid, G, tid);
        else if constexpr (s == 4) {
#if NAIVE_SSD
            naive_ssd_norm(P, l, bid, G, wid, lane);
#else
            for (int u = bid; u < 256; u += G) { int t2 = tid; asm volatile("" : "+v"(t2)); ssd_unit_b(P, l, u >> 5, (u >> 1) & 15, u & 1, lds, t2, wid, t2 & 63); }
#endif
        }
        else if constexpr (s == 5) { pg8::Gemm g{(const pg8::bf16_t*)(P.ws + WS_H), (const pg8::bf16_t*)(P.ws + WS_WOUT) + (size_t)l * D * D, T, D, D};
            pg8::StaticOrder S; S.init(T, D, G, bid); pg8::EpiResidual E{l == 0 ? P.in[I_X] : P.out, P.out, D};
            pg8::gemm_phase<pg8::EpiResidual, pg8::StaticOrder, true, true>(lds, g, S, E, tid); }
        else if constexpr (s == 6) phase_norm(P, l, 1, bid, G, wid, lane);
        else if constexpr (s == 7) { pg8::Gemm g{(const pg8::bf16_t*)(P.ws + WS_H), (const pg8::bf16_t*)(P.ws + WS_WGU) + (size_t)l * NGU * D, T, NGU, D};
            pg8::StaticOrder S; S.init(T, NGU, G, bid); pg8::EpiSwiGLU E{(pg8::bf16_t*)(P.ws + WS_U), FF};
            pg8::gemm_phase<pg8::EpiSwiGLU, pg8::StaticOrder, true, true>(lds, g, S, E, tid); }
        else { pg8::Gemm g{(const pg8::bf16_t*)(P.ws + WS_U), (const pg8::bf16_t*)(P.ws + WS_WD) + (size_t)l * D * FF, T, D, FF};
            pg8::StaticOrder S; S.init(T, D, G, bid); pg8::EpiResidual E{P.out, P.out, D};
            pg8::gemm_phase<pg8::EpiResidual, pg8::StaticOrder, true, true>(lds, g, S, E, tid); }
    }
}
template <int PH> __device__ __forceinline__ void run_all(const Params& P0, LAS unsigned char* lds, const int wid0, const int lo, const int hi) {
    if constexpr (PH < N_PHASES) {
        if (PH >= lo && PH < hi) { run_phase<PH>(P0, lds, wid0);
#if DUP_S
            if constexpr (PH >= 1 && PH < N_PHASES - 1 && ((DUP_S >> ((PH - 1) % NPH)) & 1)) { __syncthreads(); run_phase<PH>(P0, lds, wid0); }
            if constexpr (PH == 0 && ((DUP_S >> 30) & 1)) { __syncthreads(); run_phase<PH>(P0, lds, wid0); }
#endif
            if (PH + 1 < hi) {
#pragma unroll
                for (int rep = 0; rep < SYNC_REP; ++rep) grid_sync(P0.ws, lds, wid0); } }
        run_all<PH + 1>(P0, lds, wid0, lo, hi);
    }
}
__global__ void __launch_bounds__(512, 2) mega(Params P0) {
    extern __shared__ __attribute__((aligned(16))) unsigned char lds_raw[];
    LAS unsigned char* lds = (LAS unsigned char*)lds_raw;
    const int wid0 = __builtin_amdgcn_readfirstlane(threadIdx.x >> 6);
    { const bool leader = is_leader(wid0);
      if (leader) { ((volatile LAS unsigned*)(lds + BAR_LDS_OFF))[0] = 0u; ((volatile LAS unsigned*)(lds + BAR_LDS_OFF))[1] = 0u; }
      __syncthreads();
      if (P0.ph_hi - P0.ph_lo > 1) (void)xcd_barrier_post((unsigned*)(P0.ws + WS_BAR), (volatile LAS unsigned*)(lds + BAR_LDS_OFF), leader); }
    run_all<0>(P0, lds, wid0, P0.ph_lo, P0.ph_hi);
}

#ifndef ONE_LAUNCH
#define ONE_LAUNCH 1
#endif
extern "C" void kernel_launch(void* const* d_in, const int* in_sizes, int n_in, void* d_out, int out_size, void* d_ws, size_t ws_size, hipStream_t stream) {
    static int grid = 0;
    if (grid == 0) {
        if (n_in != 16 || out_size != T * D || ws_size < WS_END) { fprintf(stderr, "kernel_launch: unexpected shapes n_in %d out %d ws %zu\n", n_in, out_size, ws_size); grid = -1; return; }
        int dev = 0, cus = 0, per_cu = 0;
        hipGetDevice(&dev); hipDeviceGetAttribute(&cus, hipDeviceAttributeMultiprocessorCount, dev);
        if (hipFuncSetAttribute((const void*)mega, hipFuncAttributeMaxDynamicSharedMemorySize, LDS_BYTES) != hipSuccess) { fprintf(stderr, "kernel_launch: hipFuncSetAttribute failed\n"); grid = -1; return; }
        hipOccupancyMaxActiveBlocksPerMultiprocessor(&per_cu, (const void*)mega, 512, LDS_BYTES);
        if (per_cu < 1) { fprintf(stderr, "kernel_launch: occupancy query says %d\n", per_cu); per_cu = 1; }
        (void)hipGetLastError();
        grid = cus * per_cu;
    }
    if (grid < 0) return;
    if (hipMemsetAsync((char*)d_ws + WS_CTL, 0, 131072, stream) != hipSuccess) { fprintf(stderr, "kernel_launch: memset failed\n"); return; }
    Params p{};
    for (int i = 0; i < 16; ++i) p.in[i] = (const float*)d_in[i];
    p.out = (float*)d_out; p.ws = (unsigned char*)d_ws;
#if ONE_LAUNCH
    p.ph_lo = 0; p.ph_hi = N_PHASES;
    void* args[] = {&p};
    hipError_t e = hipLaunchCooperativeKernel((const void*)mega, dim3(grid), dim3(512), args, LDS_BYTES, stream);
    if (e != hipSuccess) fprintf(stderr, "cooperative launch failed: %s (grid %d)\n", hipGetErrorString(e), grid);
#else
    for (int ph = 0; ph < N_PHASES; ++ph) { p.ph_lo = ph; p.ph_hi = ph + 1; hipLaunchKernelGGL(mega, dim3(grid), dim3(512), LDS_BYTES, stream, p); }
#endif
}
```

Before: 2.724 ms.

## Fold RMSNorm into GEMM epilogues and keep a bf16 residual stream

Removes the two per-layer RMSNorm phases. The norm gains are folded into the transposed weights. Residual epilogues now write a bf16 residual copy plus per-row partial sums of squares, and the next GEMM epilogue applies rstd (staged in LDS) and computes the softplus dt inline. The SSD chunk and pooling work now shares one dynamic atomic work queue, and the SSD prev-state loads are hoisted ahead of the staging. This cuts phase count and grid syncs, but keeps the residual in bf16, which risks accuracy.

```diff
diff --git a/kernel.hip b/kernel.hip
--- a/kernel.hip
+++ b/kernel.hip
@@ -3,6 +3,9 @@
 #include <cstdio>
 #include <cstdint>
 namespace cg = cooperative_groups;
+#ifndef EPI_REP
+#define EPI_REP 0
+#endif
 namespace pg8 {
 #define PG8_LAS __attribute__((address_space(3)))
 typedef unsigned short bf16_t;
@@ -32,47 +35,91 @@
 };
 
 __device__ __forceinline__ unsigned cvt_pk_bf16(float lo, float hi) { unsigned r; asm volatile("v_cvt_pk_bf16_f32 %0, %1, %2" : "=v"(r) : "v"(lo), "v"(hi)); return r; }
-struct EpiStoreBf16 {
+__device__ __forceinline__ float rstd_of(const float* rs, size_t row) {
+    const f32x4 a = *(const f32x4*)(rs + row * 16), b = *(const f32x4*)(rs + row * 16 + 4), c = *(const f32x4*)(rs + row * 16 + 8), d = *(const f32x4*)(rs + row * 16 + 12);
+    const float t = (((a[0] + a[1]) + (a[2] + a[3])) + ((b[0] + b[1]) + (b[2] + b[3]))) + (((c[0] + c[1]) + (c[2] + c[3])) + ((d[0] + d[1]) + (d[2] + d[3])));
+    return __builtin_amdgcn_rsqf(t * (1.f / 1024.f) + 1e-6f);
+}
+constexpr int RSTD_LDS_OFF = 131072;
+template <class Sched> __device__ __forceinline__ int stage_rstd(const float* rs, PG8_LAS unsigned char* lds, const Sched& S, int tid) {
+    Unit u0; if (!S.next(0, u0)) return 0;
+    const int fm = (u0.pm >> 3) << 3;
+    PG8_LAS float* rl = (PG8_LAS float*)(lds + RSTD_LDS_OFF);
+#pragma unroll
+    for (int k = 0; k < 4; ++k) rl[tid + 512 * k] = rstd_of(rs, (size_t)fm * BM + tid + 512 * k);
+    __syncthreads();
+    return fm;
+}
+#define RSV_LOAD(rsv, rs, rl, fm, row0) do { _Pragma("unroll") for (int ai_ = 0; ai_ < 2; ++ai_) _Pragma("unroll") for (int m_ = 0; m_ < 4; ++m_) { \
+    const int ri_ = (row0) + ai_ * HALF + m_ * 16 - (fm) * BM; (rsv)[ai_][m_] = ((unsigned)ri_ < 2048u) ? (rl)[ri_] : rstd_of((rs), (size_t)((row0) + ai_ * HALF + m_ * 16)); } } while (0)
+__device__ __forceinline__ float softplus_f(float z) { return fmaxf(z, 0.f) + log1pf(__expf(-fabsf(z))); }
+struct EpiStoreBf16 { static constexpr bool IDEMP = true;
     static constexpr bool PERM = true, AFTER_DRAIN = false;
-    bf16_t* O; int ldc;
+    bf16_t* O; int ldc; const float* rs; float* DT; const float* dtb; const PG8_LAS float* rl; int fm;
     __device__ __forceinline__ void operator()(const f32x4 (&acc)[2][2][4][2], const Unit& u, int wr, int wc, int fr, int fq) const {
         const int row0 = u.pm * BM + wr * 64 + fr; const int col0 = u.pn * BM + wc * 32 + 8 * fq;
+        const bool dtl = (u.pn == 10) && (wc == 0) && (fq == 0);
+        float rsv[2][4];
+        RSV_LOAD(rsv, rs, rl, fm, row0);
 #pragma unroll
         for (int ai = 0; ai < 2; ++ai)
 #pragma unroll
-            for (int m = 0; m < 4; ++m) { bf16_t* rowp = O + (size_t)(row0 + ai * HALF + m * 16) * ldc + col0;
-#pragma unroll
-                for (int bj = 0; bj < 2; ++bj) { const f32x4 v0 = acc[ai][bj][m][0], v1 = acc[ai][bj][m][1];
+            for (int m = 0; m < 4; ++m) { const size_t row = (size_t)(row0 + ai * HALF + m * 16); bf16_t* rowp = O + row * ldc + col0;
+                const float rstd = rsv[ai][m];
+#pragma unroll
+                for (int bj = 0; bj < 2; ++bj) { const f32x4 v0 = acc[ai][bj][m][0] * rstd, v1 = acc[ai][bj][m][1] * rstd;
                     u32x4 w; w.x = cvt_pk_bf16(v0[0], v0[1]); w.y = cvt_pk_bf16(v0[2], v0[3]); w.z = cvt_pk_bf16(v1[0], v1[1]); w.w = cvt_pk_bf16(v1[2], v1[3]);
-                    *(u32x4*)(rowp + bj * HALF) = w; } }
+                    *(u32x4*)(rowp + bj * HALF) = w;
+                    if (bj == 1 && dtl) { f32x4 d0; d0[0] = softplus_f(v0[0] + dtb[0]); d0[1] = softplus_f(v0[1] + dtb[1]); d0[2] = softplus_f(v0[2] + dtb[2]); d0[3] = softplus_f(v0[3] + dtb[3]);
+                        *(f32x4*)(DT + row * 8) = d0; DT[row * 8 + 4] = softplus_f(v1[0] + dtb[4]); DT[row * 8 + 5] = softplus_f(v1[1] + dtb[5]); } }
+                __builtin_amdgcn_sched_barrier(0); }
     }
 };
-struct EpiResidual {
+template <bool R32> struct EpiResidual { static constexpr bool IDEMP = false;
     static constexpr bool PERM = true, AFTER_DRAIN = false;
-    const float* R; float* X; int ld;
+    const float* R; int ld; bf16_t* XB; float* RSO;
     __device__ __forceinline__ void operator()(const f32x4 (&acc)[2][2][4][2], const Unit& u, int wr, int wc, int fr, int fq) const {
         const int row0 = u.pm * BM + wr * 64 + fr; const int col0 = u.pn * BM + wc * 32 + 8 * fq;
 #pragma unroll
-        for (int ai = 0; ai < 2; ++ai)
-#pragma unroll
-            for (int m = 0; m < 4; ++m) { const size_t off = (size_t)(row0 + ai * HALF + m * 16) * ld + col0;
+        for (int ai = 0; ai < 2; ++ai) {
+            f32x4 rv[4][2][2];
+#pragma unroll
+            for (int m = 0; m < 4; ++m)
+#pragma unroll
+                for (int bj = 0; bj < 2; ++bj) { const size_t off = (size_t)(row0 + ai * HALF + m * 16) * ld + col0 + bj * HALF;
+                    if constexpr (R32) { rv[m][bj][0] = *(const f32x4*)(R + off); rv[m][bj][1] = *(const f32x4*)(R + off + 4); }
+                    else { const u32x4 q = *(const u32x4*)(XB + off);
+                        rv[m][bj][0] = (f32x4){__builtin_bit_cast(float, q.x << 16), __builtin_bit_cast(float, q.x & 0xffff0000u), __builtin_bit_cast(float, q.y << 16), __builtin_bit_cast(float, q.y & 0xffff0000u)};
+                        rv[m][bj][1] = (f32x4){__builtin_bit_cast(float, q.z << 16), __builtin_bit_cast(float, q.z & 0xffff0000u), __builtin_bit_cast(float, q.w << 16), __builtin_bit_cast(float, q.w & 0xffff0000u)}; } }
+#pragma unroll
+            for (int m = 0; m < 4; ++m) { const size_t row = (size_t)(row0 + ai * HALF + m * 16); const size_t off = row * ld + col0;
+                float ss = 0.f;
 #pragma unroll
                 for (int bj = 0; bj < 2; ++bj) {
-                    const f32x4 r0 = *(const f32x4*)(R + off + bj * HALF), r1 = *(const f32x4*)(R + off + bj * HALF + 4);
-                    *(f32x4*)(X + off + bj * HALF) = r0 + acc[ai][bj][m][0]; *(f32x4*)(X + off + bj * HALF + 4) = r1 + acc[ai][bj][m][1]; } __builtin_amdgcn_sched_barrier(0); }
+                    const f32x4 x0 = rv[m][bj][0] + acc[ai][bj][m][0], x1 = rv[m][bj][1] + acc[ai][bj][m][1];
+                    u32x4 w; w.x = cvt_pk_bf16(x0[0], x0[1]); w.y = cvt_pk_bf16(x0[2], x0[3]); w.z = cvt_pk_bf16(x1[0], x1[1]); w.w = cvt_pk_bf16(x1[2], x1[3]);
+                    *(u32x4*)(XB + off + bj * HALF) = w;
+                    ss += ((x0[0] * x0[0] + x0[1] * x0[1]) + (x0[2] * x0[2] + x0[3] * x0[3])) + ((x1[0] * x1[0] + x1[1] * x1[1]) + (x1[2] * x1[2] + x1[3] * x1[3])); }
+                ss += __builtin_bit_cast(float, __builtin_amdgcn_ds_swizzle(__builtin_bit_cast(int, ss), (16 << 10) | 0x1f));
+                { float a = ss, b = ss; asm volatile("s_nop 1\n\tv_permlane32_swap_b32 %0, %1" : "+v"(a), "+v"(b)); ss = a + b; }
+                if (fq == 0) RSO[row * 16 + u.pn * 4 + wc] = ss; }
+            __builtin_amdgcn_sched_barrier(0); }
     }
 };
 __device__ __forceinline__ float silu_f(float g) { return g * __builtin_amdgcn_rcpf(1.f + __expf(-g)); }
-struct EpiSwiGLU {
+struct EpiSwiGLU { static constexpr bool IDEMP = true;
     static constexpr bool PERM = true, AFTER_DRAIN = false;
-    bf16_t* O; int ldc;
+    bf16_t* O; int ldc; const float* rs; const PG8_LAS float* rl; int fm;
     __device__ __forceinline__ void operator()(const f32x4 (&acc)[2][2][4][2], const Unit& u, int wr, int wc, int fr, int fq) const {
         const int row0 = u.pm * BM + wr * 64 + fr; const int col0 = u.pn * HALF + wc * 32 + 8 * fq;
+        float rsv[2][4];
+        RSV_LOAD(rsv, rs, rl, fm, row0);
 #pragma unroll
         for (int ai = 0; ai < 2; ++ai)
 #pragma unroll
-            for (int m = 0; m < 4; ++m) { bf16_t* rowp = O + (size_t)(row0 + ai * HALF + m * 16) * ldc + col0;
-                const f32x4 g0 = acc[ai][0][m][0], g1 = acc[ai][0][m][1], u0 = acc[ai][1][m][0], u1 = acc[ai][1][m][1];
+            for (int m = 0; m < 4; ++m) { const size_t row = (size_t)(row0 + ai * HALF + m * 16); bf16_t* rowp = O + row * ldc + col0;
+                const float rstd = rsv[ai][m];
+                const f32x4 g0 = acc[ai][0][m][0] * rstd, g1 = acc[ai][0][m][1] * rstd, u0 = acc[ai][1][m][0] * rstd, u1 = acc[ai][1][m][1] * rstd;
                 u32x4 w; w.x = cvt_pk_bf16(silu_f(g0[0]) * u0[0], silu_f(g0[1]) * u0[1]); w.y = cvt_pk_bf16(silu_f(g0[2]) * u0[2], silu_f(g0[3]) * u0[3]);
                 w.z = cvt_pk_bf16(silu_f(g1[0]) * u1[0], silu_f(g1[1]) * u1[1]); w.w = cvt_pk_bf16(silu_f(g1[2]) * u1[2], silu_f(g1[3]) * u1[3]);
                 *(u32x4*)rowp = w; __builtin_amdgcn_sched_barrier(0); }
@@ -168,7 +215,11 @@
             }
         }
         if constexpr (ALIGN_EPI) { if (wr == 0) PG8_BAR; }
-        if constexpr (!Epi::AFTER_DRAIN) { E(acc, cur, wr, wc, fr, fq); S.done(cur); }
+        if constexpr (!Epi::AFTER_DRAIN) { E(acc, cur, wr, wc, fr, fq);
+#if EPI_REP
+            if constexpr (Epi::IDEMP) { __builtin_amdgcn_sched_barrier(0); E(acc, cur, wr, wc, fr, fq); }
+#endif
+            S.done(cur); }
         if (!has_next) break;
 #pragma unroll
         for (int a = 0; a < 2; ++a)
@@ -212,7 +263,7 @@
 constexpr size_t WS_CTL = 0;
 constexpr size_t WS_WIN = 1 * MiB, WS_WOUT = 23 * MiB, WS_WGU = 31 * MiB, WS_WD = 75 * MiB;
 constexpr size_t WS_DTW = 97 * MiB, WS_PWT = WS_DTW + 128 * 1024, WS_KM = WS_DTW + 256 * 1024, WS_CD = WS_DTW + 512 * 1024;
-constexpr size_t WS_DT = 98 * MiB, WS_H = 99 * MiB, WS_U = 131 * MiB, WS_ST = 219 * MiB, WS_PREV = 243 * MiB, WS_END = 255 * MiB;
+constexpr size_t WS_DT = 98 * MiB, WS_H = 99 * MiB, WS_U = 131 * MiB, WS_ST = 219 * MiB, WS_PREV = 243 * MiB, WS_RS = 255 * MiB, WS_XB = 266 * MiB, WS_END = 298 * MiB;
 constexpr int LDS_BYTES = 147456;
 #ifndef NAIVE_ATTN
 #define NAIVE_ATTN 0
@@ -232,7 +283,7 @@
 #ifndef DUP_MIX
 #define DUP_MIX 0
 #endif
-constexpr int NPH = 9;
+constexpr int NPH = 7;
 constexpr int N_PHASES = 2 + DEPTH * NPH;
 
 __device__ __forceinline__ float bf2f(unsigned short u) { return __builtin_bit_cast(float, (unsigned)u << 16); }
@@ -253,200 +304,69 @@
 struct Params { const float* in[16]; float* out; unsigned char* ws; int ph_lo, ph_hi; };
 enum { I_X = 0, I_NMIX, I_WIN, I_CONVW, I_CONVB, I_DTB, I_ALOG, I_DSKIP, I_SSDN, I_POOLW, I_POOLS, I_WOUT, I_NFFN, I_WGU, I_WD, I_NFIN };
 
-__device__ __forceinline__ void transpose_item(const float* W, int srcN, int c0, int k0, bf16* WT, int dstK, int n0, LAS float* scr, int lane) {
+typedef float f32x2v __attribute__((ext_vector_type(2)));
+__device__ __forceinline__ void transpose_item(const float* W, int srcN, int c0, int ncols, const float* gk, int k0, bf16* WT, int dstK, int n0, LAS float* scr, int lane) {
+    const int cq = lane & 31, kr = lane >> 5;
     if (c0 >= 0) {
-#pragma unroll 8
-        for (int i = 0; i < 32; ++i) { const int kk = 2 * i + (lane >> 5); scr[kk * 33 + (lane & 31)] = W[(size_t)(k0 + kk) * srcN + c0 + (lane & 31)]; }
+        const float* src = W + (size_t)(k0 + kr) * srcN + c0 + 2 * cq;
+#pragma unroll 16
+        for (int i = 0; i < 32; ++i) { f32x2v v = {0.f, 0.f};
+            if (2 * cq < ncols) v = *(const f32x2v*)(src + (size_t)(2 * i) * srcN);
+            scr[(2 * i + kr) * 65 + 2 * cq] = v.x; scr[(2 * i + kr) * 65 + 2 * cq + 1] = v.y; }
     }
     asm volatile("s_waitcnt lgkmcnt(0)" ::: "memory");
     const int c = lane & 7;
-#pragma unroll
-    for (int j = 0; j < 4; ++j) { const int n = (lane >> 3) + 8 * j; const LAS float* s = scr + (8 * c) * 33 + n;
+    f32x4 g0 = {1.f, 1.f, 1.f, 1.f}, g1 = g0;
+    if (gk) { g0 = *(const f32x4*)(gk + k0 + 8 * c); g1 = *(const f32x4*)(gk + k0 + 8 * c + 4); }
+#pragma unroll
+    for (int j = 0; j < 8; ++j) { const int n = (lane >> 3) + 8 * j; const LAS float* s = scr + (8 * c) * 65 + n;
         v4u o = {0u, 0u, 0u, 0u};
-        if (c0 >= 0) { o.x = pk2(s[0 * 33], s[1 * 33]); o.y = pk2(s[2 * 33], s[3 * 33]); o.z = pk2(s[4 * 33], s[5 * 33]); o.w = pk2(s[6 * 33], s[7 * 33]); }
+        if (c0 >= 0) { o.x = pk2(s[0 * 65] * g0.x, s[1 * 65] * g0.y); o.y = pk2(s[2 * 65] * g0.z, s[3 * 65] * g0.w); o.z = pk2(s[4 * 65] * g1.x, s[5 * 65] * g1.y); o.w = pk2(s[6 * 65] * g1.z, s[7 * 65] * g1.w); }
         *(v4u*)(WT + (size_t)(n0 + n) * dstK + k0 + 8 * c) = o; }
     asm volatile("s_waitcnt lgkmcnt(0)" ::: "memory");
 }
 __device__ __forceinline__ void phase_prologue(const Params& P, LAS unsigned char* lds, int bid, int G, int tid, int wid, int lane) {
-    LAS float* scr = (LAS float*)lds + wid * (64 * 33);
+    LAS float* scr = (LAS float*)lds + wid * (64 * 65);
     const int gw = bid * 8 + wid, nw = G * 8;
-    for (int it = gw; it < DEPTH * 6144; it += nw) {
-        const int l = it / 6144; int r = it % 6144;
-        if (r < 1408) { const int nb = r >> 4, kb = r & 15, n0 = nb * 32; const int c0 = n0 < 2432 ? n0 : (n0 < 2688 ? n0 + 6 : -1);
-            transpose_item(P.in[I_WIN] + (size_t)l * D * INW, INW, c0, kb * 64, (bf16*)(P.ws + WS_WIN) + (size_t)l * NIN * D, D, n0, scr, lane); }
-        else if (r < 1920) { r -= 1408; const int nb = r >> 4, kb = r & 15;
-            transpose_item(P.in[I_WOUT] + (size_t)l * D * D, D, nb * 32, kb * 64, (bf16*)(P.ws + WS_WOUT) + (size_t)l * D * D, D, nb * 32, scr, lane); }
-        else if (r < 4736) { r -= 1920; const int nb = r >> 4, kb = r & 15, n0 = nb * 32, pn = n0 >> 8, rr = n0 & 255; const int c0 = rr < 128 ? 128 * pn + rr : FF + 128 * pn + (rr - 128);
-            transpose_item(P.in[I_WGU] + (size_t)l * D * NGU, NGU, c0, kb * 64, (bf16*)(P.ws + WS_WGU) + (size_t)l * NGU * D, D, n0, scr, lane); }
-        else { r -= 4736; const int nb = r / 44, kb = r % 44;
-            transpose_item(P.in[I_WD] + (size_t)l * FF * D, D, nb * 32, kb * 64, (bf16*)(P.ws + WS_WD) + (size_t)l * D * FF, FF, nb * 32, scr, lane); }
+    for (int it = gw; it < DEPTH * 3072; it += nw) {
+        const int l = it / 3072; int r = it % 3072;
+        if (r < 704) { const int nb = r >> 4, kb = r & 15, n0 = nb * 64; const int c0 = nb < 38 ? n0 : (nb < 42 ? n0 + 6 : (nb == 42 ? 2432 : -1));
+            transpose_item(P.in[I_WIN] + (size_t)l * D * INW, INW, c0, nb == 42 ? 6 : 64, P.in[I_NMIX] + l * D, kb * 64, (bf16*)(P.ws + WS_WIN) + (size_t)l * NIN * D, D, n0, scr, lane); }
+        else if (r < 960) { r -= 704; const int nb = r >> 4, kb = r & 15;
+            transpose_item(P.in[I_WOUT] + (size_t)l * D * D, D, nb * 64, 64, nullptr, kb * 64, (bf16*)(P.ws + WS_WOUT) + (size_t)l * D * D, D, nb * 64, scr, lane); }
+        else if (r < 2368) { r -= 960; const int nb = r >> 4, kb = r & 15, n0 = nb * 64, pn = n0 >> 8, rr = n0 & 255; const int c0 = rr < 128 ? 128 * pn + rr : FF + 128 * pn + (rr - 128);
+            transpose_item(P.in[I_WGU] + (size_t)l * D * NGU, NGU, c0, 64, P.in[I_NFFN] + l * D, kb * 64, (bf16*)(P.ws + WS_WGU) + (size_t)l * NGU * D, D, n0, scr, lane); }
+        else { r -= 2368; const int nb = r / 44, kb = r % 44;
+            transpose_item(P.in[I_WD] + (size_t)l * FF * D, D, nb * 64, 64, nullptr, kb * 64, (bf16*)(P.ws + WS_WD) + (size_t)l * D * FF, FF, nb * 64, scr, lane); }
     }
     const int gt = bid * 512 + tid, nt = G * 512;
-    float* dtw = (float*)(P.ws + WS_DTW);
-    for (int i = gt; i < DEPTH * 8 * D; i += nt) { const int l = i / (8 * D), j = (i / D) & 7, k = i % D; dtw[i] = j < 6 ? P.in[I_WIN][((size_t)l * D + k) * INW + 2432 + j] : 0.f; }
+    { bf16* XB = (bf16*)(P.ws + WS_XB); float* RS = (float*)(P.ws + WS_RS);
+      for (int row = bid * 8 + wid; row < T; row += G * 8) {
+          const float* xr = P.in[I_X] + (size_t)row * D + 4 * lane; float s = 0.f;
+          v2u* o8 = (v2u*)(XB + (size_t)row * D + 4 * lane);
+#pragma unroll
+          for (int j = 0; j < 4; ++j) { const f32x4 v = *(const f32x4*)(xr + 256 * j); s += (v.x * v.x + v.y * v.y) + (v.z * v.z + v.w * v.w); v2u o; o.x = pk2(v.x, v.y); o.y = pk2(v.z, v.w); o8[64 * j] = o; }
+          s = wave_sum(s);
+          if (lane < 16) RS[(size_t)row * 16 + lane] = lane == 0 ? s : 0.f;
+      } }
     bf16* pwt = (bf16*)(P.ws + WS_PWT);
     for (int i = gt; i < DEPTH * 4 * 64 * 64; i += nt) { const int lg = i >> 12, d = (i >> 6) & 63, c = i & 63; pwt[i] = (bf16)f2bf(P.in[I_POOLW][(lg * 64 + c) * 64 + d]); }
 }
 
 __device__ __forceinline__ void phase_norm(const Params& P, int l, int mode, int bid, int G, int wid, int lane) {
-    const float* X = (mode == 0 && l == 0) ? P.in[I_X] : P.out;
-    const float* g = mode == 0 ? P.in[I_NMIX] + l * D : (mode == 1 ? P.in[I_NFFN] + l * D : P.in[I_NFIN]);
-    bf16* H = (bf16*)(P.ws + WS_H);
-    const float* dtw = (const float*)(P.ws + WS_DTW) + (size_t)l * 8 * D;
-    float* DT = (float*)(P.ws + WS_DT);
+    const bf16* XB = (const bf16*)(P.ws + WS_XB); const float* g = P.in[I_NFIN];
     f32x4 gv[4];
 #pragma unroll
     for (int j = 0; j < 4; ++j) gv[j] = *(const f32x4*)(g + 4 * lane + 256 * j);
     for (int row = bid * 8 + wid; row < T; row += G * 8) {
-        const float* xr = X + (size_t)row * D + 4 * lane;
+        const v2u* xr = (const v2u*)(XB + (size_t)row * D + 4 * lane);
         f32x4 v[4]; float s = 0.f;
 #pragma unroll
-        for (int j = 0; j < 4; ++j) { v[j] = *(const f32x4*)(xr + 256 * j); s += (v[j].x * v[j].x + v[j].y * v[j].y) + (v[j].z * v[j].z + v[j].w * v[j].w); }
+        for (int j = 0; j < 4; ++j) { const v2u q = xr[64 * j]; v[j] = (f32x4){bf2f(q.x & 0xffff), bf2f(q.x >> 16), bf2f(q.y & 0xffff), bf2f(q.y >> 16)}; s += (v[j].x * v[j].x + v[j].y * v[j].y) + (v[j].z * v[j].z + v[j].w * v[j].w); }
         const float rstd = rsqrtf(wave_sum(s) * (1.f / D) + EPS);
 #pragma unroll
-        for (int j = 0; j < 4; ++j) v[j] = (v[j] * rstd) * gv[j];
-        if (mode == 2) {
-#pragma unroll
-            for (int j = 0; j < 4; ++j) *(f32x4*)(P.out + (size_t)row * D + 4 * lane + 256 * j) = v[j];
-        } else {
-            v2u* o8 = (v2u*)(H + (size_t)row * D + 4 * lane);
-#pragma unroll
-            for (int j = 0; j < 4; ++j) { v2u o; o.x = pk2(v[j].x, v[j].y); o.y = pk2(v[j].z, v[j].w); o8[64 * j] = o; }
-            if (mode == 0) {
-                float mine = 0.f;
-#pragma unroll
-                for (int q = 0; q < 6; ++q) { float a = 0.f;
-#pragma unroll
-                    for (int j = 0; j < 4; ++j) { const f32x4 w = *(const f32x4*)(dtw + q * D + 4 * lane + 256 * j); a += (v[j].x * w.x + v[j].y * w.y) + (v[j].z * w.z + v[j].w * w.w); }
-                    a = wave_sum(a); if (lane == q) mine = a; }
-                if (lane < 6) { const float z = mine + P.in[I_DTB][l * 6 + lane]; DT[(size_t)row * 8 + lane] = fmaxf(z, 0.f) + log1pf(__expf(-fabsf(z))); }
-            }
-        }
-    }
-}
-__device__ __forceinline__ void naive_kmean(const Params& P, int bid, int tid) {
-    const bf16* U = (const bf16*)(P.ws + WS_U); float* KM = (float*)(P.ws + WS_KM);
-    const int i = bid * 512 + tid;
-    if (i < BATCH * 6 * 8 * 64) { const int d = i & 63, j = (i >> 6) & 7, bh = i >> 9, b = bh / 6, h = bh % 6;
-        float s = 0.f; for (int r = 0; r < 256; ++r) s += bf2f(U[(size_t)(b * SEQ + j * 256 + r) * NIN + UK + h * 64 + d]);
-        KM[i] = s * (1.f / 256.f); }
-}
-__device__ __forceinline__ void naive_attn_query(const Params& P, int qi, int lane) {
-    const bf16* U = (const bf16*)(P.ws + WS_U); const float* KM = (const float*)(P.ws + WS_KM); bf16* MIX = (bf16*)(P.ws + WS_H);
-    const int t = qi & 2047, bh = qi >> 11, b = bh / 6, h = bh % 6, blk = t >> 8;
-    float q[64];
-    { const v4u* qp = (const v4u*)(U + (size_t)(b * SEQ + t) * NIN + UQ + h * 64);
-#pragma unroll
-      for (int c = 0; c < 8; ++c) { const v4u w = qp[c]; q[8*c] = bf2f(w.x & 0xffff); q[8*c+1] = bf2f(w.x >> 16); q[8*c+2] = bf2f(w.y & 0xffff); q[8*c+3] = bf2f(w.y >> 16);
-          q[8*c+4] = bf2f(w.z & 0xffff); q[8*c+5] = bf2f(w.z >> 16); q[8*c+6] = bf2f(w.w & 0xffff); q[8*c+7] = bf2f(w.w >> 16); } }
-    unsigned sel = 0;
-    if (blk <= 3) sel = (1u << blk) - 1u;
-    else {
-        float gate[8];
-        const float qd = bf2f(U[(size_t)(b * SEQ + t) * NIN + UQ + h * 64 + lane]);
-#pragma unroll
-        for (int j = 0; j < 8; ++j) { const float g = wave_sum(qd * KM[((size_t)bh * 8 + j) * 64 + lane]); gate[j] = j < blk ? g : -3e38f; }
-#pragma unroll
-        for (int r = 0; r < 3; ++r) { int best = 0; float bv = -3.4e38f;
-#pragma unroll
-            for (int j = 0; j < 8; ++j) { const bool ok = !((sel >> j) & 1u) && gate[j] > bv; bv = ok ? gate[j] : bv; best = ok ? j : best; }
-            sel |= 1u << best; }
-    }
-#pragma unroll 1
-    for (int dh = 0; dh < 2; ++dh) {
-        float m = -1e30f, lsum = 0.f, o[32];
-#pragma unroll
-        for (int d = 0; d < 32; ++d) o[d] = 0.f;
-        for (int jb = 0; jb <= blk; ++jb) {
-            const bool own = jb == blk;
-            if (!own && !((sel >> jb) & 1u)) continue;
-            const int kend = own ? (t & 255) + 1 : 256;
-            for (int kk = lane; kk < kend; kk += 64) {
-                const v4u* kp = (const v4u*)(U + (size_t)(b * SEQ + jb * 256 + kk) * NIN + UK + h * 64);
-                float s = 0.f;
-#pragma unroll
-                for (int c = 0; c < 8; ++c) { const v4u w = kp[c];
-                    s += q[8*c] * bf2f(w.x & 0xffff) + q[8*c+1] * bf2f(w.x >> 16) + q[8*c+2] * bf2f(w.y & 0xffff) + q[8*c+3] * bf2f(w.y >> 16)
-                       + q[8*c+4] * bf2f(w.z & 0xffff) + q[8*c+5] * bf2f(w.z >> 16) + q[8*c+6] * bf2f(w.w & 0xffff) + q[8*c+7] * bf2f(w.w >> 16); }
-                s *= 0.125f;
-                const float mn = fmaxf(m, s), a = __expf(m - mn), p = __expf(s - mn);
-                lsum = lsum * a + p; m = mn;
-                const v4u* vp = (const v4u*)((const bf16*)kp + 384 + dh * 32);
-#pragma unroll
-                for (int c = 0; c < 4; ++c) { const v4u w = vp[c];
-                    o[8*c] = o[8*c] * a + p * bf2f(w.x & 0xffff); o[8*c+1] = o[8*c+1] * a + p * bf2f(w.x >> 16); o[8*c+2] = o[8*c+2] * a + p * bf2f(w.y & 0xffff); o[8*c+3] = o[8*c+3] * a + p * bf2f(w.y >> 16);
-                    o[8*c+4] = o[8*c+4] * a + p * bf2f(w.z & 0xffff); o[8*c+5] = o[8*c+5] * a + p * bf2f(w.z >> 16); o[8*c+6] = o[8*c+6] * a + p * bf2f(w.w & 0xffff); o[8*c+7] = o[8*c+7] * a + p * bf2f(w.w >> 16); }
-            }
-        }
-        const float M = wave_max(m), sc = __expf(m - M);
-        const float L = wave_sum(lsum * sc);
-        float outv = 0.f;
-#pragma unroll
-        for (int d = 0; d < 32; ++d) { const float s = wave_sum(o[d] * sc); outv = lane == d ? s : outv; }
-        if (lane < 32) MIX[(size_t)(b * SEQ + t) * D + h * 64 + dh * 32 + lane] = (bf16)f2bf(outv / L);
-    }
-}
-__device__ __forceinline__ void naive_ssd(const Params& P, int l, int bh, LAS unsigned char* lds, int tid) {
-    const bf16* U = (const bf16*)(P.ws + WS_U); const float* DT = (const float*)(P.ws + WS_DT); float* YT = (float*)(P.ws + WS_ST);
-    const int b = bh / 6, h = bh % 6, g = h / 3;
-    LAS float* xs = (LAS float*)lds; LAS float* Bs = xs + 32 * 64; LAS float* Cs = Bs + 32 * 128; LAS float* dts = Cs + 32 * 128; LAS float* dAs = dts + 32;
-    const float a = -__expf(P.in[I_ALOG][l * 6 + h]), Dk = P.in[I_DSKIP][l * 6 + h];
-    const float* cw = P.in[I_CONVW] + (size_t)l * 4 * XBC; const float* cb = P.in[I_CONVB] + (size_t)l * XBC;
-    const int p = tid >> 3, ns = (tid & 7) * 16;
-    float hst[16];
-#pragma unroll
-    for (int i = 0; i < 16; ++i) hst[i] = 0.f;
-    for (int t0 = 0; t0 < SEQ; t0 += 32) {
-        __syncthreads();
-        for (int idx = tid; idx < 32 * 320; idx += 512) {
-            const int tt = idx / 320, c = idx % 320;
-            const int ch = c < 64 ? h * 64 + c : (c < 192 ? 384 + g * 128 + (c - 64) : 640 + g * 128 + (c - 192));
-            float acc = cb[ch];
-#pragma unroll
-            for (int k = 0; k < 4; ++k) { const int ts = t0 + tt - 3 + k; if (ts >= 0) acc += cw[k * XBC + ch] * bf2f(U[(size_t)(b * SEQ + ts) * NIN + UXS + ch]); }
-            const float v = silu(acc);
-            if (c < 64) xs[tt * 64 + c] = v; else if (c < 192) Bs[tt * 128 + c - 64] = v; else Cs[tt * 128 + c - 192] = v;
-        }
-        if (tid < 32) { const float dt = DT[(size_t)(b * SEQ + t0 + tid) * 8 + h]; dts[tid] = dt; dAs[tid] = __expf(dt * a); }
-        __syncthreads();
-        for (int tt = 0; tt < 32; ++tt) {
-            const float xv = xs[tt * 64 + p], dA = dAs[tt], coef = dts[tt] * xv;
-            float y = 0.f;
-#pragma unroll
-            for (int i = 0; i < 16; ++i) { hst[i] = hst[i] * dA + coef * Bs[tt * 128 + ns + i]; y += hst[i] * Cs[tt * 128 + ns + i]; }
-            y += SWZ_XOR(y, 1); y += SWZ_XOR(y, 2); y += SWZ_XOR(y, 4);
-            if ((tid & 7) == 0) { const size_t row = (size_t)(b * SEQ + t0 + tt);
-                const float z = bf2f(U[row * NIN + UZ + h * 64 + p]);
-                YT[row * 384 + h * 64 + p] = (y + Dk * xv) * silu(z); }
-        }
-    }
-}
-__device__ __forceinline__ void naive_ssd_norm(const Params& P, int l, int bid, int G, int wid, int lane) {
-    const float* YT = (const float*)(P.ws + WS_ST); bf16* MIX = (bf16*)(P.ws + WS_H);
-    for (int it = bid * 8 + wid; it < T * 2; it += G * 8) {
-        const int row = it >> 1, g = it & 1;
-        const float* y = YT + (size_t)row * 384 + g * 192;
-        const float v0 = y[lane], v1 = y[lane + 64], v2 = y[lane + 128];
-        const float r = rsqrtf(wave_sum(v0 * v0 + v1 * v1 + v2 * v2) * (1.f / 192.f) + EPS);
-        const float* nw = P.in[I_SSDN] + l * 384 + g * 192;
-        bf16* o = MIX + (size_t)row * D + 384 + g * 192;
-        o[lane] = (bf16)f2bf(v0 * r * nw[lane]); o[lane + 64] = (bf16)f2bf(v1 * r * nw[lane + 64]); o[lane + 128] = (bf16)f2bf(v2 * r * nw[lane + 128]);
-    }
-}
-__device__ __forceinline__ void naive_pool(const Params& P, int l, int item, LAS unsigned char* lds, int tid) {
-    const bf16* U = (const bf16*)(P.ws + WS_U); bf16* MIX = (bf16*)(P.ws + WS_H);
-    LAS float* diff = (LAS float*)lds;
-    const int tok0 = item * 8;
-    __syncthreads();
-    for (int idx = tid; idx < 8 * 256; idx += 512) { const int tt = idx >> 8, c = idx & 255, g = c >> 6, W = 2 << g; const int row = tok0 + tt, pos = row & (SEQ - 1);
-        const int cnt = pos + 1 < W ? pos + 1 : W; float s = 0.f;
-        for (int i = 0; i < cnt; ++i) s += bf2f(U[(size_t)(row - i) * NIN + UP + c]);
-        diff[idx] = s / (float)cnt - bf2f(U[(size_t)row * NIN + UP + c]); }
-    __syncthreads();
-    for (int idx = tid; idx < 8 * 256; idx += 512) { const int tt = idx >> 8, dc = idx & 255, g = dc >> 6, dd = dc & 63;
-        const float* w = P.in[I_POOLW] + ((size_t)(l * 4 + g) * 64) * 64 + dd; float acc = 0.f;
-        for (int c = 0; c < 64; ++c) acc += diff[tt * 256 + g * 64 + c] * w[c * 64];
-        MIX[(size_t)(tok0 + tt) * D + 768 + dc] = (bf16)f2bf(acc * P.in[I_POOLS][l * 256 + dc]); }
+        for (int j = 0; j < 4; ++j) *(f32x4*)(P.out + (size_t)row * D + 4 * lane + 256 * j) = (v[j] * rstd) * gv[j];
+    }
 }
 typedef float f32x16 __attribute__((ext_vector_type(16)));
 typedef short s16x8 __attribute__((ext_vector_type(8)));
@@ -610,43 +530,51 @@
     asm volatile("" : "+s"(alog), "+s"(convw), "+s"(convb));
     const size_t row0 = (size_t)b * SEQ + c * 128;
     LAS float* dts = (LAS float*)(lds + S_DT); LAS float* acs = (LAS float*)(lds + S_AC); LAS float* das = (LAS float*)(lds + S_DA);
+    const int cc = tid & 63, tg = tid >> 6;
+    const bool conv_on = cc < (PHASE_A ? 40 : 56);
+    const int ch = cc < 24 ? g * 192 + cc * 8 : (cc < 40 ? 384 + g * 128 + (cc - 24) * 8 : 640 + g * 128 + (cc - 40) * 8);
+    v4u rows[19];
+    if (conv_on) {
+        const bf16* src = U + (row0 + tg * 16) * NIN + UXS + ch;
+        const bool has_prev = !(c == 0 && tg == 0);
+#pragma unroll
+        for (int k = 0; k < 3; ++k) { rows[k] = (v4u){0u, 0u, 0u, 0u}; if (has_prev) rows[k] = *(const v4u*)(src - (size_t)(3 - k) * NIN); }
+#pragma unroll
+        for (int t = 0; t < 16; ++t) rows[3 + t] = *(const v4u*)(src + (size_t)t * NIN);
+    }
     if (tid < 384) { const int hh3 = tid >> 7, li = tid & 127, h = 3 * g + hh3; const float dt = DT[(row0 + li) * 8 + h]; dts[tid] = dt; das[tid] = dt * -__expf(alog[l * 6 + h]); }
     __syncthreads();
-    if (tid < 384) { const int hh3 = tid >> 7, li = tid & 127; float s = 0.f; for (int i = 0; i <= li; ++i) s += das[hh3 * 128 + i]; acs[tid] = s; }
-    __syncthreads();
-    const int cc = tid & 63, tg = tid >> 6;
-    if (cc < (PHASE_A ? 40 : 56)) {
-        const int ch = cc < 24 ? g * 192 + cc * 8 : (cc < 40 ? 384 + g * 128 + (cc - 24) * 8 : 640 + g * 128 + (cc - 40) * 8);
+    if (tid < 384) {
+        const int hh3 = tid >> 7, li = tid & 127; float s = 0.f;
+#pragma unroll
+        for (int q = 0; q < 32; ++q) { const f32x4 v = *(LAS const f32x4*)(das + hh3 * 128 + 4 * q);
+            s += (4 * q <= li ? v.x : 0.f); s += (4 * q + 1 <= li ? v.y : 0.f); s += (4 * q + 2 <= li ? v.z : 0.f); s += (4 * q + 3 <= li ? v.w : 0.f); }
+        acs[tid] = s; }
+    __syncthreads();
+    if (conv_on) {
         const float* cw = convw + (size_t)l * 4 * XBC + ch; const float* cb = convb + (size_t)l * XBC + ch;
-        float w[4][8], bias[8], xw[3][8];
+        float w[4][8], bias[8];
 #pragma unroll
         for (int k = 0; k < 4; ++k) { const f32x4 a = *(const f32x4*)(cw + k * XBC), d = *(const f32x4*)(cw + k * XBC + 4);
             w[k][0] = a.x; w[k][1] = a.y; w[k][2] = a.z; w[k][3] = a.w; w[k][4] = d.x; w[k][5] = d.y; w[k][6] = d.z; w[k][7] = d.w; }
         { const f32x4 a = *(const f32x4*)cb, d = *(const f32x4*)(cb + 4); bias[0] = a.x; bias[1] = a.y; bias[2] = a.z; bias[3] = a.w; bias[4] = d.x; bias[5] = d.y; bias[6] = d.z; bias[7] = d.w; }
-        const bf16* src = U + (row0 + tg * 16) * NIN + UXS + ch;
-        const bool has_prev = !(c == 0 && tg == 0);
-#pragma unroll
-        for (int k = 0; k < 3; ++k) { v4u q = {0u, 0u, 0u, 0u}; if (has_prev) q = *(const v4u*)(src - (size_t)(3 - k) * NIN);
-            xw[k][0] = bf2f(q.x & 0xffff); xw[k][1] = bf2f(q.x >> 16); xw[k][2] = bf2f(q.y & 0xffff); xw[k][3] = bf2f(q.y >> 16);
-            xw[k][4] = bf2f(q.z & 0xffff); xw[k][5] = bf2f(q.z >> 16); xw[k][6] = bf2f(q.w & 0xffff); xw[k][7] = bf2f(q.w >> 16); }
         const int hh3 = cc >> 3;
         const float ac_end = acs[(cc < 24 ? hh3 : 0) * 128 + 127];
         LAS unsigned char* dst = lds + (cc < 24 ? S_X + cc * 16 : (cc < 40 ? S_B + (cc - 24) * 16 : S_C + (cc - 40) * 16));
         const int dstride = cc < 24 ? SX_S : SB_S;
+#define UNPK(q, j) ((j) == 0 ? bf2f((q).x & 0xffff) : (j) == 1 ? bf2f((q).x >> 16) : (j) == 2 ? bf2f((q).y & 0xffff) : (j) == 3 ? bf2f((q).y >> 16) : (j) == 4 ? bf2f((q).z & 0xffff) : (j) == 5 ? bf2f((q).z >> 16) : (j) == 6 ? bf2f((q).w & 0xffff) : bf2f((q).w >> 16))
 #pragma unroll
         for (int t = 0; t < 16; ++t) {
-            const v4u q = *(const v4u*)(src + (size_t)t * NIN);
-            float cur[8] = {bf2f(q.x & 0xffff), bf2f(q.x >> 16), bf2f(q.y & 0xffff), bf2f(q.y >> 16), bf2f(q.z & 0xffff), bf2f(q.z >> 16), bf2f(q.w & 0xffff), bf2f(q.w >> 16)};
             const int tok = tg * 16 + t;
             float sc = 1.f;
             if (PHASE_A && cc < 24) sc = dts[hh3 * 128 + tok] * __expf(ac_end - acs[hh3 * 128 + tok]);
             float o[8];
 #pragma unroll
-            for (int j = 0; j < 8; ++j) { const float a = bias[j] + w[0][j] * xw[0][j] + w[1][j] * xw[1][j] + w[2][j] * xw[2][j] + w[3][j] * cur[j]; o[j] = silu(a) * sc;
-                xw[0][j] = xw[1][j]; xw[1][j] = xw[2][j]; xw[2][j] = cur[j]; }
+            for (int j = 0; j < 8; ++j) { const float a = bias[j] + w[0][j] * UNPK(rows[t], j) + w[1][j] * UNPK(rows[t + 1], j) + w[2][j] * UNPK(rows[t + 2], j) + w[3][j] * UNPK(rows[t + 3], j); o[j] = silu(a) * sc; }
             v4u pk; pk.x = pk2(o[0], o[1]); pk.y = pk2(o[2], o[3]); pk.z = pk2(o[4], o[5]); pk.w = pk2(o[6], o[7]);
             *(LAS v4u*)(dst + tok * dstride) = pk;
         }
+#undef UNPK
     }
     __syncthreads();
 }
@@ -698,10 +626,13 @@
 __device__ __forceinline__ void ssd_unit_b(const Params& P, int l, int b, int c, int g, LAS unsigned char* lds, int tid, int wid, int lane) {
     const float* dskip = P.in[I_DSKIP]; const float* ssdn = P.in[I_SSDN];
     asm volatile("" : "+s"(dskip), "+s"(ssdn));
+    v4u pq[3][2];
+    { const bf16* PV0 = (const bf16*)(P.ws + WS_PREV);
+#pragma unroll
+      for (int hh3 = 0; hh3 < 3; ++hh3) { const v4u* src = (const v4u*)(PV0 + ((size_t)((b * 16 + c) * 6 + 3 * g + hh3)) * 8192) + tid; pq[hh3][0] = src[0]; pq[hh3][1] = src[512]; } }
     __syncthreads();
     ssd_stage<false>(P, l, b, c, g, lds, tid);
     const bf16* U = (const bf16*)(P.ws + WS_U); bf16* MIX = (bf16*)(P.ws + WS_H);
-    const bf16* PV = (const bf16*)(P.ws + WS_PREV);
     LAS float* dts = (LAS float*)(lds + S_DT); LAS float* acs = (LAS float*)(lds + S_AC); LAS float* ssb = (LAS float*)(lds + S_DA);
     const size_t row0 = (size_t)b * SEQ + c * 128;
     const int r = lane & 31, hh = lane >> 5, lt = wid & 3, pb = wid >> 2, i16 = lane & 15, b16 = (lane >> 4) & 1;
@@ -711,9 +642,7 @@
     for (int hh3 = 0; hh3 < 3; ++hh3) {
         const int h = 3 * g + hh3;
         __syncthreads();
-        { const v4u* src = (const v4u*)(PV + ((size_t)((b * 16 + c) * 6 + h)) * 8192) + tid;
-          const v4u q0 = src[0], q1 = src[512];
-          *(LAS v4u*)(lds + S_PREV + (tid >> 4) * SB_S + (tid & 15) * 16) = q0; *(LAS v4u*)(lds + S_PREV + (32 + (tid >> 4)) * SB_S + (tid & 15) * 16) = q1; }
+        *(LAS v4u*)(lds + S_PREV + (tid >> 4) * SB_S + (tid & 15) * 16) = pq[hh3][0]; *(LAS v4u*)(lds + S_PREV + (32 + (tid >> 4)) * SB_S + (tid & 15) * 16) = pq[hh3][1];
         __syncthreads();
         f32x16 acc;
 #pragma unroll
@@ -913,50 +842,43 @@
     else if constexpr (PH == N_PHASES - 1) phase_norm(P, 0, 2, bid, G, wid, lane);
     else {
         constexpr int l = (PH - 1) / NPH, s = (PH - 1) % NPH;
-        if constexpr (s == 0) phase_norm(P, l, 0, bid, G, wid, lane);
-        else if constexpr (s == 1) { pg8::Gemm g{(const pg8::bf16_t*)(P.ws + WS_H), (const pg8::bf16_t*)(P.ws + WS_WIN) + (size_t)l * NIN * D, T, NIN, D};
-            pg8::StaticOrder S; S.init(T, NIN, G, bid); pg8::EpiStoreBf16 E{(pg8::bf16_t*)(P.ws + WS_U), NIN};
+        float* RS = (float*)(P.ws + WS_RS);
+        if constexpr (s == 0) { pg8::Gemm g{(const pg8::bf16_t*)(P.ws + WS_XB), (const pg8::bf16_t*)(P.ws + WS_WIN) + (size_t)l * NIN * D, T, NIN, D};
+            pg8::StaticOrder S; S.init(T, NIN, G, bid); const int fm = pg8::stage_rstd(RS + (size_t)(2 * l) * T * 16, lds, S, tid);
+            pg8::EpiStoreBf16 E{(pg8::bf16_t*)(P.ws + WS_U), NIN, RS + (size_t)(2 * l) * T * 16, (float*)(P.ws + WS_DT), P.in[I_DTB] + l * 6, (const LAS float*)(lds + pg8::RSTD_LDS_OFF), fm};
             pg8::gemm_phase<pg8::EpiStoreBf16, pg8::StaticOrder, true, true>(lds, g, S, E, tid); }
-        else if constexpr (s == 2) {
-#if NAIVE_ATTN
-            for (int qi = bid * 8 + wid; qi < BATCH * 6 * SEQ; qi += G * 8) naive_attn_query(P, qi, lane);
-#else
+        else if constexpr (s == 1) {
             if (G == 256) {
                 for (int k = 0; k < 2 * (1 + (DUP_MIX & 1)); ++k) { const int u = (k & 1) == 0 ? bid : 383 - bid;
                     if ((k & 1) == 1 && bid >= 128) continue;
                     int t2 = tid; asm volatile("" : "+v"(t2));
                     attn_unit(P, (u % 48) / 6, (u % 48) % 6, 7 - u / 48, lds, t2, wid, t2 & 63); }
             } else for (int u = bid; u < 384; u += G) attn_unit(P, (u % 48) / 6, (u % 48) % 6, 7 - u / 48, lds, tid, wid, lane);
-#endif
-#if NAIVE_POOL
-            for (int it = bid; it < T / 8; it += G) naive_pool(P, l, it, lds, tid);
-#else
-            for (int rp = 0; rp < 1 + ((DUP_MIX >> 1) & 1); ++rp) for (int u = bid; u < T / 64; u += G) { int t2 = tid; asm volatile("" : "+v"(t2)); pool_unit(P, l, u, lds, t2, wid, t2 & 63); }
-#endif
-#if NAIVE_SSD
-            for (int bh = bid; bh < BATCH * 6; bh += G) naive_ssd(P, l, bh, lds, tid);
-#else
-            for (int rp = 0; rp < 1 + ((DUP_MIX >> 2) & 1); ++rp) for (int u = bid; u < 256; u += G) if (((u >> 1) & 15) != 15) { int t2 = tid; asm volatile("" : "+v"(t2)); ssd_unit_a(P, l, u >> 5, (u >> 1) & 15, u & 1, lds, t2, wid, t2 & 63); }
-#endif
+            { unsigned* qctr = (unsigned*)(P.ws + WS_CTL) + 64 * (l + 1);
+              volatile LAS unsigned* qslot = (volatile LAS unsigned*)(lds + BAR_LDS_OFF + 8);
+              for (;;) {
+                  __syncthreads();
+                  if (tid == 0) *qslot = __hip_atomic_fetch_add(qctr, 1u, __ATOMIC_RELAXED, __HIP_MEMORY_SCOPE_AGENT);
+                  __syncthreads();
+                  const int q = (int)*qslot;
+                  if (q >= 240 + 256) break;
+                  int t2 = tid; asm volatile("" : "+v"(t2));
+                  if (q < 240) { const int bb = q / 30, rem = q % 30; ssd_unit_a(P, l, bb, rem >> 1, rem & 1, lds, t2, wid, t2 & 63); }
+                  else pool_unit(P, l, q - 240, lds, t2, wid, t2 & 63);
+              } }
         }
-        else if constexpr (s == 3) ssd_scan(P, bid, G, tid);
-        else if constexpr (s == 4) {
-#if NAIVE_SSD
-            naive_ssd_norm(P, l, bid, G, wid, lane);
-#else
-            for (int u = bid; u < 256; u += G) { int t2 = tid; asm volatile("" : "+v"(t2)); ssd_unit_b(P, l, u >> 5, (u >> 1) & 15, u & 1, lds, t2, wid, t2 & 63); }
-#endif
-        }
-        else if constexpr (s == 5) { pg8::Gemm g{(const pg8::bf16_t*)(P.ws + WS_H), (const pg8::bf16_t*)(P.ws + WS_WOUT) + (size_t)l * D * D, T, D, D};
-            pg8::StaticOrder S; S.init(T, D, G, bid); pg8::EpiResidual E{l == 0 ? P.in[I_X] : P.out, P.out, D};
-            pg8::gemm_phase<pg8::EpiResidual, pg8::StaticOrder, true, true>(lds, g, S, E, tid); }
-        else if constexpr (s == 6) phase_norm(P, l, 1, bid, G, wid, lane);
-        else if constexpr (s == 7) { pg8::Gemm g{(const pg8::bf16_t*)(P.ws + WS_H), (const pg8::bf16_t*)(P.ws + WS_WGU) + (size_t)l * NGU * D, T, NGU, D};
-            pg8::StaticOrder S; S.init(T, NGU, G, bid); pg8::EpiSwiGLU E{(pg8::bf16_t*)(P.ws + WS_U), FF};
+        else if constexpr (s == 2) ssd_scan(P, bid, G, tid);
+        else if constexpr (s == 3) { for (int u = bid; u < 256; u += G) { int t2 = tid; asm volatile("" : "+v"(t2)); ssd_unit_b(P, l, u >> 5, (u >> 1) & 15, u & 1, lds, t2, wid, t2 & 63); } }
+        else if constexpr (s == 4) { pg8::Gemm g{(const pg8::bf16_t*)(P.ws + WS_H), (const pg8::bf16_t*)(P.ws + WS_WOUT) + (size_t)l * D * D, T, D, D};
+            pg8::StaticOrder S; S.init(T, D, G, bid); pg8::EpiResidual<l == 0> E{P.in[I_X], D, (pg8::bf16_t*)(P.ws + WS_XB), RS + (size_t)(2 * l + 1) * T * 16};
+            pg8::gemm_phase<pg8::EpiResidual<l == 0>, pg8::StaticOrder, true, true>(lds, g, S, E, tid); }
+        else if constexpr (s == 5) { pg8::Gemm g{(const pg8::bf16_t*)(P.ws + WS_XB), (const pg8::bf16_t*)(P.ws + WS_WGU) + (size_t)l * NGU * D, T, NGU, D};
+            pg8::StaticOrder S; S.init(T, NGU, G, bid); const int fm = pg8::stage_rstd(RS + (size_t)(2 * l + 1) * T * 16, lds, S, tid);
+            pg8::EpiSwiGLU E{(pg8::bf16_t*)(P.ws + WS_U), FF, RS + (size_t)(2 * l + 1) * T * 16, (const LAS float*)(lds + pg8::RSTD_LDS_OFF), fm};
             pg8::gemm_phase<pg8::EpiSwiGLU, pg8::StaticOrder, true, true>(lds, g, S, E, tid); }
         else { pg8::Gemm g{(const pg8::bf16_t*)(P.ws + WS_U), (const pg8::bf16_t*)(P.ws + WS_WD) + (size_t)l * D * FF, T, D, FF};
-            pg8::StaticOrder S; S.init(T, D, G, bid); pg8::EpiResidual E{P.out, P.out, D};
-            pg8::gemm_phase<pg8::EpiResidual, pg8::StaticOrder, true, true>(lds, g, S, E, tid); }
+            pg8::StaticOrder S; S.init(T, D, G, bid); pg8::EpiResidual<false> E{nullptr, D, (pg8::bf16_t*)(P.ws + WS_XB), RS + (size_t)(2 * l + 2) * T * 16};
+            pg8::gemm_phase<pg8::EpiResidual<false>, pg8::StaticOrder, true, true>(lds, g, S, E, tid); }
     }
 }
 template <int PH> __device__ __forceinline__ void run_all(const Params& P0, LAS unsigned char* lds, const int wid0, const int lo, const int hi) {
```

Measured after the change: 2.432 ms. 10.7% less time.
